# Optimization experiments

Hardware: AMD Instinct MI355X
Metric: run time of the kernel (lower is better)

Reference implementation:

```python
"""Hybrid bidirectional encoder trunk: DEPTH layers, each made of three sandwich-normalised sub-layers.

  1. parallel head-group token mixer: one combined input projection whose columns are partitioned
     among (A) windowed grouped-query softmax attention (+-128 tokens, banded 128-blocks, learned
     per-head sink logit, shared T5 relative-position bias), (B) bidirectional chunked gated linear
     attention (GLA, low-rank forget gate, per-head group norm, swish output gate) and (C) a centred
     width-4 depthwise conv followed by a bidirectional Griffin RG-LRU with a GeLU gate branch;
     head-group outputs are concatenated and sent through one output projection.
  2. cross-attention (4 heads) from the sequence into 256 fixed memory tokens.
  3. dense squared-ReLU MLP (hidden 4*D_MODEL).
Inputs : x (BATCH, SEQ, D_MODEL) float32, mem (BATCH, 256, D_MODEL) float32, plus per-layer weights.
Output : (BATCH, SEQ, D_MODEL).
"""
import math
import jax, jax.numpy as jnp
from jax import lax
import numpy as np

D_MODEL = 2048
BATCH = 4
SEQ = 2048
DEPTH = 4

MEM_LEN = 256
A_HEAD_DIM = 128
A_HEADS = D_MODEL // 256
A_KV_HEADS = A_HEADS // 4
A_GROUP = A_HEADS // A_KV_HEADS
WINDOW = 128
BLOCK = 128
N_BUCKETS = 32
MAX_DISTANCE = 128
B_HEADS = D_MODEL // 512
B_KEY_DIM = 64
B_VAL_DIM = 128
GATE_RANK = 16
GATE_TAU = 16.0
GLA_CHUNK = 16
C_WIDTH = D_MODEL // 4
C_BLOCKS = 4
C_BLOCK_DIM = C_WIDTH // C_BLOCKS
CONV_WIDTH = 4
CONV_LEFT = 2
LRU_C = 8.0
X_HEADS = 4
X_HEAD_DIM = D_MODEL // X_HEADS
D_FF = 4 * D_MODEL
EPS = 1e-6
NEG_INF = -1e30

A_Q = A_HEADS * A_HEAD_DIM
A_KV = A_KV_HEADS * A_HEAD_DIM
B_QK = B_HEADS * B_KEY_DIM
B_V = B_HEADS * B_VAL_DIM
SPLIT_SIZES = (A_Q, A_KV, A_KV, B_QK, B_QK, B_V, B_V, GATE_RANK, GATE_RANK, C_WIDTH, C_WIDTH)
D_IN = sum(SPLIT_SIZES)
D_MIX = A_Q + B_V + C_WIDTH


def rmsnorm(x, g):
    xf = x.astype(jnp.float32)
    y = xf * lax.rsqrt(jnp.mean(jnp.square(xf), axis=-1, keepdims=True) + EPS)
    return (y * g.astype(jnp.float32)).astype(x.dtype)


def t5_bucket(rel):
    nb = N_BUCKETS // 2
    max_exact = nb // 2
    ret = jnp.where(rel > 0, nb, 0)
    n = jnp.abs(rel)
    nf = jnp.maximum(n, 1).astype(jnp.float32)
    large = max_exact + (jnp.log(nf / max_exact) / math.log(MAX_DISTANCE / max_exact)
                         * (nb - max_exact)).astype(jnp.int32)
    large = jnp.minimum(large, nb - 1)
    return ret + jnp.where(n < max_exact, n, large)


def windowed_gqa(q, k, v, rel_table, sink):
    bsz, seq = q.shape[:2]
    nblk = seq // BLOCK
    qb = q.reshape(bsz, nblk, BLOCK, A_KV_HEADS, A_GROUP, A_HEAD_DIM)

    def band(t):
        tp = jnp.pad(t, ((0, 0), (BLOCK, BLOCK), (0, 0), (0, 0)))
        tp = tp.reshape(bsz, nblk + 2, BLOCK, A_KV_HEADS, A_HEAD_DIM)
        return jnp.concatenate([tp[:, :-2], tp[:, 1:-1], tp[:, 2:]], axis=2)

    kb, vb = band(k), band(v)
    s = jnp.einsum('bnqhgd,bnkhd->bnhgqk', qb, kb).astype(jnp.float32) * (A_HEAD_DIM ** -0.5)
    qi = jnp.arange(BLOCK)[:, None]
    kj = jnp.arange(3 * BLOCK)[None, :]
    rel = kj - BLOCK - qi
    bias = rel_table.astype(jnp.float32)[t5_bucket(rel)]
    bias = jnp.transpose(bias, (2, 0, 1)).reshape(A_KV_HEADS, A_GROUP, BLOCK, 3 * BLOCK)
    kpos = jnp.arange(nblk)[:, None] * BLOCK + jnp.arange(3 * BLOCK)[None, :] - BLOCK
    valid = (jnp.abs(rel) <= WINDOW)[None] & ((kpos >= 0) & (kpos < seq))[:, None, :]
    s = jnp.where(valid[None, :, None, None], s + bias, NEG_INF)
    sink_col = jnp.broadcast_to(sink.astype(jnp.float32).reshape(A_KV_HEADS, A_GROUP, 1, 1),
                                s.shape[:-1] + (1,))
    p = jax.nn.softmax(jnp.concatenate([s, sink_col], axis=-1), axis=-1)[..., :-1]
    o = jnp.einsum('bnhgqk,bnkhd->bnqhgd', p.astype(v.dtype), vb)
    return o.reshape(bsz, seq, A_Q)


def gla_chunked(q, k, v, log_a, inclusive):
    bsz, nh, seq, dk = q.shape
    dv = v.shape[-1]
    nc = seq // GLA_CHUNK
    q = q.reshape(bsz, nh, nc, GLA_CHUNK, dk)
    k = k.reshape(bsz, nh, nc, GLA_CHUNK, dk)
    log_a = log_a.reshape(bsz, nh, nc, GLA_CHUNK, dk)
    v = v.reshape(bsz, nh, nc, GLA_CHUNK, dv)
    b = jnp.cumsum(log_a, axis=3)
    idx = jnp.arange(GLA_CHUNK)
    mask = (idx[:, None] >= idx[None, :]) if inclusive else (idx[:, None] > idx[None, :])
    m3 = mask[:, :, None]
    diff = b[:, :, :, :, None, :] - b[:, :, :, None, :, :]
    decay = jnp.where(m3, jnp.exp(jnp.where(m3, diff, 0.0)), 0.0)
    attn = jnp.einsum('bhnid,bhnjd,bhnijd->bhnij', q, k, decay)
    o = jnp.einsum('bhnij,bhnjd->bhnid', attn, v)
    b_last = b[:, :, :, -1, :]
    u = jnp.einsum('bhncd,bhnce->bhnde', k * jnp.exp(b_last[:, :, :, None, :] - b), v)

    def step(state, xs):
        dec, un = xs
        return dec[..., None] * state + un, state

    s0 = jnp.zeros((bsz, nh, dk, dv), jnp.float32)
    _, s_prev = lax.scan(step, s0, (jnp.moveaxis(jnp.exp(b_last), 2, 0), jnp.moveaxis(u, 2, 0)))
    s_prev = jnp.moveaxis(s_prev, 0, 2)
    o = o + jnp.einsum('bhncd,bhnde->bhnce', q * jnp.exp(b), s_prev)
    return o.reshape(bsz, nh, seq, dv)


def gla_mixer(q, k, v, g, zf, zb, w2f, b2f, w2b, b2b, gn):
    bsz, seq = q.shape[:2]
    f32 = jnp.float32

    def heads(t, d):
        return t.astype(f32).reshape(bsz, seq, B_HEADS, d).transpose(0, 2, 1, 3)

    qh = heads(q, B_KEY_DIM) * (B_KEY_DIM ** -0.5)
    kh = heads(k, B_KEY_DIM)
    vh = heads(v, B_VAL_DIM)
    la_f = heads(jax.nn.log_sigmoid(zf.astype(f32) @ w2f.astype(f32) + b2f.astype(f32)) / GATE_TAU, B_KEY_DIM)
    la_b = heads(jax.nn.log_sigmoid(zb.astype(f32) @ w2b.astype(f32) + b2b.astype(f32)) / GATE_TAU, B_KEY_DIM)
    o_f = gla_chunked(qh, kh, vh, la_f, True)
    flip = lambda t: jnp.flip(t, axis=2)
    o_b = flip(gla_chunked(flip(qh), flip(kh), flip(vh), flip(la_b), False))
    o = o_f + o_b
    o = o * lax.rsqrt(jnp.mean(jnp.square(o), axis=-1, keepdims=True) + EPS)
    o = o.transpose(0, 2, 1, 3).reshape(bsz, seq, B_V) * gn.astype(f32)
    return (o * jax.nn.silu(g.astype(f32))).astype(q.dtype)


def linear_scan(a, u, reverse):
    def combine(l, r):
        return (l[0] * r[0], r[0] * l[1] + r[1])
    _, h = lax.associative_scan(combine, (a, u), reverse=reverse, axis=1)
    return h


def rglru_mixer(xc, y, conv_w, conv_b, w_a, b_a, w_x, b_x, lam):
    bsz, seq, _ = xc.shape
    f32 = jnp.float32
    xp = jnp.pad(xc, ((0, 0), (CONV_LEFT, CONV_WIDTH - 1 - CONV_LEFT), (0, 0)))
    xconv = sum(xp[:, j:j + seq] * conv_w[j] for j in range(CONV_WIDTH)) + conv_b
    xf = xconv.astype(f32)
    xblk = xf.reshape(bsz, seq, C_BLOCKS, C_BLOCK_DIM)
    r = jax.nn.sigmoid(jnp.einsum('btgi,sgij->sbtgj', xblk, w_a.astype(f32)).reshape(2, bsz, seq, C_WIDTH)
                       + b_a.astype(f32)[:, None, None])
    i = jax.nn.sigmoid(jnp.einsum('btgi,sgij->sbtgj', xblk, w_x.astype(f32)).reshape(2, bsz, seq, C_WIDTH)
                       + b_x.astype(f32)[:, None, None])
    log_a = -LRU_C * r * jax.nn.softplus(-lam.astype(f32))[:, None, None]
    a = jnp.exp(log_a)
    u = jnp.sqrt(-jnp.expm1(2.0 * log_a)) * (i * xf[None])
    h = linear_scan(a[0], u[0], False) + linear_scan(a[1], u[1], True)
    return (h * jax.nn.gelu(y.astype(f32))).astype(xc.dtype)


def cross_attention(xn, memn, wq, wk, wv, wo):
    bsz, seq, _ = xn.shape
    mlen = memn.shape[1]
    q = (xn @ wq).reshape(bsz, seq, X_HEADS, X_HEAD_DIM)
    k = (memn @ wk).reshape(bsz, mlen, X_HEADS, X_HEAD_DIM)
    v = (memn @ wv).reshape(bsz, mlen, X_HEADS, X_HEAD_DIM)
    s = jnp.einsum('bthd,bmhd->bhtm', q, k).astype(jnp.float32) * (X_HEAD_DIM ** -0.5)
    p = jax.nn.softmax(s, axis=-1)
    o = jnp.einsum('bhtm,bmhd->bthd', p.astype(v.dtype), v).reshape(bsz, seq, D_MODEL)
    return o @ wo


def setup_inputs(seed: int = 0) -> dict:
    key = jax.random.key(seed)
    ks = jax.random.split(key, 32)
    f32 = jnp.float32
    L = DEPTH

    def nrm(k, shape, scale):
        return jax.random.normal(k, shape, f32) * scale

    def gain(k, shape):
        return 1.0 + 0.05 * jax.random.normal(k, shape, f32)

    a_init = jax.random.uniform(ks[17], (L, 2, C_WIDTH), f32, 0.9, 0.999) ** (1.0 / LRU_C)
    lru_lambda = jnp.log(a_init) - jnp.log1p(-a_init)
    return {
        'x': nrm(ks[0], (BATCH, SEQ, D_MODEL), 1.0),
        'mem': nrm(ks[1], (BATCH, MEM_LEN, D_MODEL), 1.0),
        'rel_bias': nrm(ks[2], (N_BUCKETS, A_HEADS), 0.5),
        'w_in': nrm(ks[3], (L, D_MODEL, D_IN), D_MODEL ** -0.5),
        'w_out': nrm(ks[4], (L, D_MIX, D_MODEL), D_MIX ** -0.5),
        'attn_sink': nrm(ks[5], (L, A_HEADS), 0.5),
        'gla_w2_f': nrm(ks[6], (L, GATE_RANK, B_QK), GATE_RANK ** -0.5),
        'gla_b2_f': nrm(ks[7], (L, B_QK), 0.1),
        'gla_w2_b': nrm(ks[8], (L, GATE_RANK, B_QK), GATE_RANK ** -0.5),
        'gla_b2_b': nrm(ks[9], (L, B_QK), 0.1),
        'gla_norm': gain(ks[10], (L, B_V)),
        'conv_w': nrm(ks[11], (L, CONV_WIDTH, C_WIDTH), CONV_WIDTH ** -0.5),
        'conv_b': nrm(ks[12], (L, C_WIDTH), 0.02),
        'lru_wa': nrm(ks[13], (L, 2, C_BLOCKS, C_BLOCK_DIM, C_BLOCK_DIM), C_BLOCK_DIM ** -0.5),
        'lru_ba': nrm(ks[14], (L, 2, C_WIDTH), 0.1),
        'lru_wx': nrm(ks[15], (L, 2, C_BLOCKS, C_BLOCK_DIM, C_BLOCK_DIM), C_BLOCK_DIM ** -0.5),
        'lru_bx': nrm(ks[16], (L, 2, C_WIDTH), 0.1),
        'lru_lambda': lru_lambda,
        'xq': nrm(ks[18], (L, D_MODEL, D_MODEL), D_MODEL ** -0.5),
        'xk': nrm(ks[19], (L, D_MODEL, D_MODEL), D_MODEL ** -0.5),
        'xv': nrm(ks[20], (L, D_MODEL, D_MODEL), D_MODEL ** -0.5),
        'xo': nrm(ks[21], (L, D_MODEL, D_MODEL), D_MODEL ** -0.5),
        'w_up': nrm(ks[22], (L, D_MODEL, D_FF), D_MODEL ** -0.5),
        'w_down': nrm(ks[23], (L, D_FF, D_MODEL), D_FF ** -0.5),
        'norm_mix_pre': gain(ks[24], (L, D_MODEL)),
        'norm_mix_post': gain(ks[25], (L, D_MODEL)),
        'norm_mem': gain(ks[26], (L, D_MODEL)),
        'norm_x_pre': gain(ks[27], (L, D_MODEL)),
        'norm_x_post': gain(ks[28], (L, D_MODEL)),
        'norm_ff_pre': gain(ks[29], (L, D_MODEL)),
        'norm_ff_post': gain(ks[30], (L, D_MODEL)),
    }


def reference(x, mem, rel_bias, w_in, w_out, attn_sink, gla_w2_f, gla_b2_f, gla_w2_b, gla_b2_b,
              gla_norm, conv_w, conv_b, lru_wa, lru_ba, lru_wx, lru_bx, lru_lambda,
              xq, xk, xv, xo, w_up, w_down, norm_mix_pre, norm_mix_post, norm_mem,
              norm_x_pre, norm_x_post, norm_ff_pre, norm_ff_post):
    bsz, seq, _ = x.shape
    offsets = np.cumsum(SPLIT_SIZES)[:-1].tolist()
    for l in range(DEPTH):
        h = rmsnorm(x, norm_mix_pre[l])
        aq, ak, av, bq, bk, bv, bg, zf, zb, cx, cy = jnp.split(h @ w_in[l], offsets, axis=-1)
        oa = windowed_gqa(aq.reshape(bsz, seq, A_HEADS, A_HEAD_DIM),
                          ak.reshape(bsz, seq, A_KV_HEADS, A_HEAD_DIM),
                          av.reshape(bsz, seq, A_KV_HEADS, A_HEAD_DIM),
                          rel_bias, attn_sink[l])
        ob = gla_mixer(bq, bk, bv, bg, zf, zb, gla_w2_f[l], gla_b2_f[l], gla_w2_b[l], gla_b2_b[l], gla_norm[l])
        oc = rglru_mixer(cx, cy, conv_w[l], conv_b[l], lru_wa[l], lru_ba[l], lru_wx[l], lru_bx[l], lru_lambda[l])
        mixed = jnp.concatenate([oa, ob.astype(oa.dtype), oc.astype(oa.dtype)], axis=-1) @ w_out[l]
        x = x + rmsnorm(mixed, norm_mix_post[l])
        h = rmsnorm(x, norm_x_pre[l])
        memn = rmsnorm(mem, norm_mem[l])
        x = x + rmsnorm(cross_attention(h, memn, xq[l], xk[l], xv[l], xo[l]), norm_x_post[l])
        h = rmsnorm(x, norm_ff_pre[l])
        ff = jnp.square(jax.nn.relu(h @ w_up[l])) @ w_down[l]
        x = x + rmsnorm(ff, norm_ff_post[l])
    return x
```

## Files before the change

### kernel.hip

```cpp
#include <hip/hip_runtime.h>
#include <cstdint>
#include <cstdio>

__device__ __forceinline__ float lane_xor_f(float v, int mask, int lane) { return __builtin_bit_cast(float, __builtin_amdgcn_ds_bpermute((lane ^ mask) << 2, __builtin_bit_cast(int, v))); }
namespace pg8 {
#define PG8_LAS __attribute__((address_space(3)))
typedef unsigned short bf16_t;
typedef short bf16x8 __attribute__((ext_vector_type(8)));
typedef float f32x4 __attribute__((ext_vector_type(4)));
typedef unsigned u32x4 __attribute__((ext_vector_type(4)));
constexpr int BM = 256, BK = 64, HALF = 128, HTB = HALF * BK * 2  , STAGE_BYTES = 8 * HTB, NXCD = 8, WGM = 8;

__host__ __device__ __forceinline__ int lds_byte(int r, int c) { const int st = (r >> 4) * 2 + (c >> 5), rr = r & 15, cc = c & 31, ob = rr * 64 + cc * 2; return st * 1024 + (ob ^ (((ob >> 9) & 1) << 5)); }
__host__ __device__ __forceinline__ void stage_rc(int b, int& R, int& C) { const int st = b / 1024, sb = b % 1024, swz = sb ^ (((sb >> 9) & 1) << 5); R = (st >> 1) * 16 + swz / 64; C = (st & 1) * 32 + (swz % 64) / 2; }
__host__ __device__ __forceinline__ int perm32(int rho) { const int n = rho >> 4, i = rho & 15; return 8 * (i >> 2) + 4 * n + (i & 3); }

struct Unit { int pm, pn, om, on, kind; };
struct Gemm { const bf16_t* A; const bf16_t* Bt; int M, N, K; };

struct StaticOrder {
    int nM, nN, nwg, G, c;
    __host__ __device__ void init(int M, int N, int G_, int c_) { nM = M / BM; nN = N / BM; nwg = nM * nN; G = G_; c = c_; }
    __host__ __device__ bool next(int i, Unit& u) const {
        const long L = (long)i * G + c; if (L >= nwg) return false;
        int wgid = (int)L; { const int q = nwg / NXCD, r = nwg % NXCD, xcd = wgid % NXCD, off = wgid / NXCD; wgid = (xcd < r ? xcd * (q + 1) : r * (q + 1) + (xcd - r) * q) + off; }
        const int nig = WGM * nN, gid = wgid / nig, fm = gid * WGM, gsz = (nM - fm) < WGM ? (nM - fm) : WGM;
        u.pm = fm + ((wgid % nig) % gsz); u.pn = (wgid % nig) / gsz; u.om = u.pm; u.on = u.pn; u.kind = 0; return true;
    }
    __device__ __forceinline__ void a_ready(const Unit&) const {}
    __device__ __forceinline__ void done(const Unit&) const {}
};
struct KvOrder {
    int G, c, NL, l0, memn_p0, memn_ps, xk_p0, xv_p0, w_ps;
    __host__ __device__ bool next(int i, Unit& u) const {
        const long L = (long)i * G + c; if (L >= (long)NL * 64) return false;
        const int l = (int)L / 64, r = (int)L % 64;
        if (r < 32) { const int pm = r & 3, pn = r >> 2; u.kind = 0; u.pm = memn_p0 + l * memn_ps + pm; u.pn = xk_p0 + l * w_ps + pn; u.om = (l0 + l) * 4 + pm; u.on = pn; }
        else { const int q = r - 32, pm = q & 7, pn = q >> 3; u.kind = 1; u.pm = xv_p0 + l * w_ps + pm; u.pn = memn_p0 + l * memn_ps + pn; u.om = (l0 + l) * 8 + pm; u.on = pn; }
        return true;
    }
    __device__ __forceinline__ void a_ready(const Unit&) const {}
    __device__ __forceinline__ void done(const Unit&) const {}
};

__device__ __forceinline__ unsigned cvt_pk_bf16(float lo, float hi) { unsigned r; asm volatile("v_cvt_pk_bf16_f32 %0, %1, %2" : "=v"(r) : "v"(lo), "v"(hi)); return r; }

template <int ACT  > struct EpiBf16 {
    static constexpr bool PERM = true, AFTER_DRAIN = false;
    bf16_t* O; int ldc; bf16_t* O1; int ldc1; const float* rs;
    __device__ __forceinline__ void operator()(const f32x4 (&acc)[2][2][4][2], const Unit& u, int wr, int wc, int fr, int fq) const {
        bf16_t* base = u.kind ? O1 : O; const int ld = u.kind ? ldc1 : ldc;
        const int row0 = u.om * BM + wr * 64 + fr, col0 = u.on * BM + wc * 32 + 8 * fq;
#pragma unroll
        for (int ai = 0; ai < 2; ++ai)
#pragma unroll
            for (int m = 0; m < 4; ++m) { bf16_t* rowp = base + (size_t)(row0 + ai * HALF + m * 16) * ld + col0;
                const float sc = rs ? rs[row0 + ai * HALF + m * 16] : 1.f;
#pragma unroll
                for (int bj = 0; bj < 2; ++bj) { f32x4 v0 = acc[ai][bj][m][0] * sc, v1 = acc[ai][bj][m][1] * sc;
                    if (ACT == 1) {
#pragma unroll
                        for (int j = 0; j < 4; ++j) { const float a = fmaxf(v0[j], 0.f), b = fmaxf(v1[j], 0.f); v0[j] = a * a; v1[j] = b * b; } }
                    u32x4 w; w.x = cvt_pk_bf16(v0[0], v0[1]); w.y = cvt_pk_bf16(v0[2], v0[3]); w.z = cvt_pk_bf16(v1[0], v1[1]); w.w = cvt_pk_bf16(v1[2], v1[3]);
                    *(u32x4*)(rowp + bj * HALF) = w; } }
    }
};
struct EpiF32 {
    static constexpr bool PERM = false, AFTER_DRAIN = false;
    float* C; int ldc;
    __device__ __forceinline__ void operator()(const f32x4 (&acc)[2][2][4][2], const Unit& u, int wr, int wc, int fr, int fq) const {
        const int row0 = u.om * BM + wr * 64 + fr, col0 = u.on * BM + wc * 32 + 4 * fq;
#pragma unroll
        for (int ai = 0; ai < 2; ++ai)
#pragma unroll
            for (int m = 0; m < 4; ++m) { float* rowp = C + (size_t)(row0 + ai * HALF + m * 16) * ldc + col0;
#pragma unroll
                for (int bj = 0; bj < 2; ++bj)
#pragma unroll
                    for (int n = 0; n < 2; ++n) *(f32x4*)(rowp + bj * HALF + n * 16) = acc[ai][bj][m][n]; }
    }
};

template <class Epi, class Sched, bool ALIGN_EPI = false, bool SP2 = false>
__device__ __forceinline__ void gemm_phase(PG8_LAS unsigned char* lds, const Gemm g, const Sched& S, const Epi& E, const int tid_in) {
    int tid_ = tid_in; asm volatile("" : "+v"(tid_));
    const int tid = tid_, wid = __builtin_amdgcn_readfirstlane(tid >> 6), lane = tid & 63, wr = wid >> 2, wc = wid & 3, fr = lane & 15, fq = lane >> 4;
    const int K = g.K, nt = K / BK;
    unsigned voffA[2], voffB[2];
#pragma unroll
    for (int i = 0; i < 2; ++i) { int R, C; stage_rc(tid * 16 + i * 8192, R, C); const int Rb = Epi::PERM ? ((R & ~31) + perm32(R & 31)) : R;
        voffA[i] = (unsigned)(R * K + C) * 2u; voffB[i] = (unsigned)(Rb * K + C) * 2u; }
    const size_t kstep = (size_t)(BK * 2);
    const size_t hstep = (size_t)HALF * K * 2;
    const size_t tstep = 2 * hstep;
    const unsigned ldsw = (unsigned)wid * 1024u;
    const int aoff = lds_byte(wr * 64 + fr, fq * 8), boff = lds_byte(wc * 32 + fr, fq * 8);
#define PG8_SA(b, h) (((b) * 2 + (h)) * HTB)
#define PG8_SB(b, h) ((4 + (b) * 2 + (h)) * HTB)
#define PG8_STAGE(bufoff, gbase, voff) do { _Pragma("unroll") for (int _i = 0; _i < 2; ++_i) \
        __builtin_amdgcn_global_load_lds((const unsigned*)((const char*)(gbase) + (voff)[_i]), (PG8_LAS unsigned*)(lds + (bufoff) + ldsw + _i * 8192), 16, 0, 0); } while (0)
#define PG8_LDA(dst, b, h) do { _Pragma("unroll") for (int m = 0; m < 4; ++m) _Pragma("unroll") for (int k = 0; k < 2; ++k) dst[m][k] = *(const PG8_LAS bf16x8*)(lds + PG8_SA(b, h) + aoff + m * 2048 + k * 1024); } while (0)
#define PG8_LDB(dst, b, h) do { _Pragma("unroll") for (int n = 0; n < 2; ++n) _Pragma("unroll") for (int k = 0; k < 2; ++k) dst[n][k] = *(const PG8_LAS bf16x8*)(lds + PG8_SB(b, h) + boff + n * 2048 + k * 1024); } while (0)
#define PG8_MMA(ai, bj, At, Bt) do { __builtin_amdgcn_s_setprio(1); _Pragma("unroll") for (int m = 0; m < 4; ++m) _Pragma("unroll") for (int n = 0; n < 2; ++n) _Pragma("unroll") for (int k = 0; k < 2; ++k) \
        acc[ai][bj][m][n] = __builtin_amdgcn_mfma_f32_16x16x32_bf16(Bt[n][k], At[m][k], acc[ai][bj][m][n], 0, 0, 0); __builtin_amdgcn_s_setprio(0); } while (0)
#define PG8_WAIT_V(n) asm volatile("s_waitcnt vmcnt(" #n ")" ::: "memory")
#define PG8_WAIT_L(n) asm volatile("s_waitcnt lgkmcnt(" #n ")" ::: "memory")
#define PG8_BAR __builtin_amdgcn_s_barrier()
#define PG8_SCHED __builtin_amdgcn_sched_barrier(0)
    Unit cur, nxt; int ui = 0;
    if (!S.next(0, cur)) return;
    f32x4 acc[2][2][4][2];
#pragma unroll
    for (int a = 0; a < 2; ++a)
#pragma unroll
        for (int b = 0; b < 2; ++b)
#pragma unroll
            for (int m = 0; m < 4; ++m)
#pragma unroll
                for (int n = 0; n < 2; ++n) acc[a][b][m][n] = (f32x4){0.f, 0.f, 0.f, 0.f};
    bf16x8 At[4][2], B0[2][2], B1[2][2];
    const char* cA = (const char*)g.A + (size_t)cur.pm * tstep; const char* cB = (const char*)g.Bt + (size_t)cur.pn * tstep;
    S.a_ready(cur);
    if constexpr (SP2) {
        PG8_STAGE(PG8_SB(0, 0), cB, voffB); PG8_STAGE(PG8_SB(0, 1), cB + hstep, voffB); PG8_STAGE(PG8_SA(0, 0), cA, voffA); PG8_STAGE(PG8_SA(0, 1), cA + hstep, voffA);
        if (wr == 1) PG8_BAR;
        PG8_WAIT_V(2); PG8_BAR;
        PG8_STAGE(PG8_SB(1, 0), cB + kstep, voffB); PG8_STAGE(PG8_SA(1, 0), cA + kstep, voffA); PG8_STAGE(PG8_SB(1, 1), cB + hstep + kstep, voffB);
        PG8_WAIT_V(6); PG8_BAR;
    } else {
        PG8_STAGE(PG8_SB(0, 0), cB, voffB); PG8_STAGE(PG8_SA(0, 0), cA, voffA); PG8_STAGE(PG8_SB(0, 1), cB + hstep, voffB); PG8_STAGE(PG8_SA(0, 1), cA + hstep, voffA);
        if (wr == 1) PG8_BAR;
        PG8_WAIT_V(4); PG8_BAR;
        PG8_STAGE(PG8_SB(1, 0), cB + kstep, voffB); PG8_STAGE(PG8_SA(1, 0), cA + kstep, voffA); PG8_STAGE(PG8_SB(1, 1), cB + hstep + kstep, voffB);
        PG8_WAIT_V(6); PG8_BAR;
    }
    for (;;) {
        const bool has_next = S.next(ui + 1, nxt);
        const char* nA = has_next ? (const char*)g.A + (size_t)nxt.pm * tstep : cA; const char* nB = has_next ? (const char*)g.Bt + (size_t)nxt.pn * tstep : cB;
        for (int t = 0; t < nt; t += 2) {
            const bool last = (t == nt - 2);
            const char* a1 = cA + (size_t)(t + 1) * kstep;
            const char* a2 = last ? nA : cA + (size_t)(t + 2) * kstep; const char* b2 = last ? nB : cB + (size_t)(t + 2) * kstep;
            const char* a3 = a2 + kstep; const char* b3 = b2 + kstep;
            if (last && has_next) S.a_ready(nxt);
            if constexpr (SP2) {
            PG8_LDB(B0, 0, 0); PG8_LDB(B1, 0, 1); PG8_SCHED; PG8_LDA(At, 0, 0); PG8_STAGE(PG8_SA(1, 1), a1 + hstep, voffA);
            PG8_WAIT_V(8); PG8_WAIT_L(0); PG8_BAR; PG8_MMA(0, 0, At, B0); PG8_MMA(0, 1, At, B1); PG8_BAR; PG8_SCHED;
            PG8_LDA(At, 0, 1); PG8_STAGE(PG8_SB(0, 0), b2, voffB); PG8_STAGE(PG8_SB(0, 1), b2 + hstep, voffB); PG8_STAGE(PG8_SA(0, 0), a2, voffA);
            PG8_WAIT_V(8); PG8_WAIT_L(0); PG8_BAR; PG8_MMA(1, 0, At, B0); PG8_MMA(1, 1, At, B1); PG8_BAR; PG8_SCHED;
            PG8_LDB(B0, 1, 0); PG8_LDB(B1, 1, 1); PG8_SCHED; PG8_LDA(At, 1, 0); PG8_STAGE(PG8_SA(0, 1), a2 + hstep, voffA);
            PG8_WAIT_V(8); PG8_WAIT_L(0); PG8_BAR; PG8_MMA(0, 0, At, B0); PG8_MMA(0, 1, At, B1); PG8_BAR; PG8_SCHED;
            PG8_LDA(At, 1, 1); PG8_STAGE(PG8_SB(1, 0), b3, voffB); PG8_STAGE(PG8_SB(1, 1), b3 + hstep, voffB); PG8_STAGE(PG8_SA(1, 0), a3, voffA);
            PG8_WAIT_V(8); PG8_WAIT_L(0); PG8_BAR; PG8_MMA(1, 0, At, B0); PG8_MMA(1, 1, At, B1); PG8_BAR; PG8_SCHED;
            } else {
            PG8_LDB(B0, 0, 0); PG8_SCHED; PG8_LDA(At, 0, 0); PG8_STAGE(PG8_SA(1, 1), a1 + hstep, voffA);
            PG8_WAIT_L(8); PG8_BAR; PG8_WAIT_L(0); PG8_MMA(0, 0, At, B0); PG8_BAR; PG8_SCHED;
            PG8_LDB(B1, 0, 1); PG8_STAGE(PG8_SB(0, 0), b2, voffB);
            PG8_BAR; PG8_WAIT_L(0); PG8_MMA(0, 1, At, B1); PG8_BAR;
            PG8_LDA(At, 0, 1); PG8_STAGE(PG8_SA(0, 0), a2, voffA);
            PG8_BAR; PG8_WAIT_L(0); PG8_MMA(1, 0, At, B0); PG8_BAR; PG8_SCHED;
            PG8_STAGE(PG8_SB(0, 1), b2 + hstep, voffB);
            PG8_WAIT_V(6); PG8_BAR; PG8_MMA(1, 1, At, B1); PG8_BAR;
            PG8_LDB(B0, 1, 0); PG8_SCHED; PG8_LDA(At, 1, 0); PG8_STAGE(PG8_SA(0, 1), a2 + hstep, voffA);
            PG8_WAIT_L(8); PG8_BAR; PG8_WAIT_L(0); PG8_MMA(0, 0, At, B0); PG8_BAR; PG8_SCHED;
            PG8_LDB(B1, 1, 1); PG8_STAGE(PG8_SB(1, 0), b3, voffB);
            PG8_BAR; PG8_WAIT_L(0); PG8_MMA(0, 1, At, B1); PG8_BAR;
            PG8_LDA(At, 1, 1); PG8_STAGE(PG8_SA(1, 0), a3, voffA);
            PG8_BAR; PG8_WAIT_L(0); PG8_MMA(1, 0, At, B0); PG8_BAR; PG8_SCHED;
            PG8_STAGE(PG8_SB(1, 1), b3 + hstep, voffB);
            PG8_WAIT_V(6); PG8_BAR; PG8_MMA(1, 1, At, B1); PG8_BAR;
            }
        }
        if constexpr (ALIGN_EPI) { if (wr == 0) PG8_BAR; }
        if constexpr (!Epi::AFTER_DRAIN) { E(acc, cur, wr, wc, fr, fq); S.done(cur); }
        if (!has_next) break;
#pragma unroll
        for (int a = 0; a < 2; ++a)
#pragma unroll
            for (int b = 0; b < 2; ++b)
#pragma unroll
                for (int m = 0; m < 4; ++m)
#pragma unroll
                    for (int n = 0; n < 2; ++n) acc[a][b][m][n] = (f32x4){0.f, 0.f, 0.f, 0.f};
        cur = nxt; cA = nA; cB = nB; ++ui;
        if constexpr (ALIGN_EPI) { if (wr == 1) PG8_BAR; }
    }
    PG8_WAIT_V(0);
    if constexpr (!ALIGN_EPI) { if (wr == 0) PG8_BAR; }
    PG8_BAR;
    if constexpr (Epi::AFTER_DRAIN) { E.fused(acc, cur, wr, wc, fr, fq, lds, wid, lane); S.done(cur); }
#undef PG8_SA
#undef PG8_SB
#undef PG8_STAGE
#undef PG8_LDA
#undef PG8_LDB
#undef PG8_MMA
#undef PG8_WAIT_V
#undef PG8_WAIT_L
#undef PG8_BAR
#undef PG8_SCHED
}
}

constexpr int D = 2048, BATCH = 4, SEQ = 2048, DEPTH = 4, M = BATCH * SEQ, MEM_LEN = 256, MM = BATCH * MEM_LEN;
constexpr int DIN = 4128, DFF = 8192;
constexpr int O_AQ = 0, O_AK = 1024, O_AV = 1280, O_BQ = 1536, O_BK = 1792, O_BV = 2048, O_BG = 2560, O_ZF = 3072, O_ZB = 3088, O_CX = 3104, O_CY = 3616;
constexpr int NPB = 4096;
constexpr int PB_CX = 3072, PB_CY = 3584;
constexpr float EPS = 1e-6f;
constexpr int NWAVES = 8, NTHREADS = 512;

#ifndef PROBE_REP
#define PROBE_REP 0
#endif
#ifndef NWL
#define NWL 4
#endif
constexpr size_t MiB = 1u << 20;
constexpr size_t WS_CTL = 0, CTL_ZERO_BYTES = 1 * MiB;
constexpr size_t WS_W = 1 * MiB, WL_BYTES = 121 * MiB;
constexpr size_t WL_IN = 0, WL_OUT = 16 * MiB, WL_XQ = 24 * MiB, WL_XK = 32 * MiB, WL_XV = 40 * MiB, WL_XO = 48 * MiB, WL_UP = 56 * MiB, WL_DOWN = 88 * MiB, WL_Z = 120 * MiB, WL_LRUG = 120 * MiB + 256 * 1024;
constexpr size_t WS_XN = WS_W + NWL * WL_BYTES;
constexpr size_t WS_MEMN = WS_XN + 32 * MiB;
constexpr size_t WS_KX = WS_MEMN + 16 * MiB;
constexpr size_t WS_VT = WS_KX + 16 * MiB;
constexpr size_t WS_Y = WS_VT + 16 * MiB;
constexpr size_t WS_Z = WS_Y + 64 * MiB;
constexpr size_t WS_BIG = WS_Z + 1 * MiB;
constexpr size_t WS_PB = WS_BIG;
constexpr size_t WS_MIX = WS_BIG + 64 * MiB;
constexpr size_t WS_GLAU = WS_BIG + 96 * MiB;
constexpr size_t WS_MISC = WS_BIG + 128 * MiB;
constexpr size_t WS_H = WS_BIG;
constexpr size_t WS_Q = WS_BIG, WS_O = WS_BIG + 32 * MiB;
constexpr size_t WS_LRU = WS_BIG + 136 * MiB;
constexpr size_t WS_END = WS_LRU + 24 * MiB;
constexpr int CW_TMO = 0, CW_BAR = 4096;

constexpr int RING_OFF = 0, RING_BYTES = 131072, SCR_BYTES = 143360;
constexpr int LDSCTL_OFF = SCR_BYTES, MISC_OFF = LDSCTL_OFF + 320;
constexpr int LDS_BYTES = 147456;

#define GAS __attribute__((address_space(1)))
#define LAS __attribute__((address_space(3)))
typedef unsigned short bf16;
typedef unsigned v4u __attribute__((ext_vector_type(4)));
typedef unsigned v2u __attribute__((ext_vector_type(2)));
typedef float f32x4 __attribute__((ext_vector_type(4)));
typedef short bf16x8 __attribute__((ext_vector_type(8)));
typedef short s16x4 __attribute__((ext_vector_type(4)));
#define LDS_WAIT() asm volatile("s_waitcnt lgkmcnt(0)" ::: "memory")
#define VM_WAIT() asm volatile("s_waitcnt vmcnt(0)" ::: "memory")
__device__ __forceinline__ unsigned f2bf(float f) { unsigned u = __builtin_bit_cast(unsigned, f); return (u + 0x7fffu + ((u >> 16) & 1u)) >> 16; }
__device__ __forceinline__ unsigned pk2(float lo, float hi) { return f2bf(lo) | (f2bf(hi) << 16); }
__device__ __forceinline__ float bf2f(unsigned short b) { return __builtin_bit_cast(float, (unsigned)b << 16); }
__device__ __forceinline__ float wave_sum(float v, int lane) {
#pragma unroll
    for (int o = 1; o < 64; o <<= 1) v += lane_xor_f(v, o, lane);
    return v;
}
__device__ __forceinline__ float wave_max(float v, int lane) {
#pragma unroll
    for (int o = 1; o < 64; o <<= 1) v = fmaxf(v, lane_xor_f(v, o, lane));
    return v;
}
__device__ __forceinline__ float sigmoidf_(float x) { return __builtin_amdgcn_rcpf(1.f + __builtin_amdgcn_exp2f(-1.4426950408889634f * x)); }
__device__ __forceinline__ float softplusf_(float x) { return fmaxf(x, 0.f) + 0.6931471805599453f * __builtin_amdgcn_logf(1.f + __builtin_amdgcn_exp2f(-1.4426950408889634f * fabsf(x))); }
__device__ __forceinline__ float gelu_tanh(float x) { return x * sigmoidf_(1.5957691216057308f * (x + 0.044715f * x * x * x)); }
__device__ __forceinline__ int t5_bucket(int rel) {
    const int ret = rel > 0 ? 16 : 0; const int n = rel < 0 ? -rel : rel;
    if (n < 8) return ret + n;
    int k = 0; while (k < 7 && (64 << (k + 1)) <= n * n) ++k;
    return ret + 8 + k;
}

struct Frame {
    LAS unsigned char* lds;
    int tid, lane, wave, G, bx;
};

__device__ __forceinline__ void p0_transpose_item(const float* W, int K, int N, int c0, bf16* WT, int r0, int nblk, const float* gk, LAS float* scr, int item, int lane) {
    const int kb = item / nblk, nb = item % nblk, k0 = 64 * kb, n0 = 32 * nb;
    const int c = lane & 7;
    f32x4 g0 = {1.f, 1.f, 1.f, 1.f}, g1 = {1.f, 1.f, 1.f, 1.f};
    if (gk) { g0 = *(const GAS f32x4*)(gk + k0 + 8 * c); g1 = *(const GAS f32x4*)(gk + k0 + 8 * c + 4); }
    f32x4 wv[8];
#pragma unroll
    for (int i = 0; i < 8; ++i) wv[i] = *(const GAS f32x4*)(W + (size_t)(k0 + 8 * i + (lane >> 3)) * N + c0 + n0 + 4 * (lane & 7));
#pragma unroll
    for (int i = 0; i < 8; ++i) { LAS float* d = scr + (8 * i + (lane >> 3)) * 33 + 4 * (lane & 7); d[0] = wv[i].x; d[1] = wv[i].y; d[2] = wv[i].z; d[3] = wv[i].w; }
    LDS_WAIT(); asm volatile("" ::: "memory");
#pragma unroll
    for (int j = 0; j < 4; ++j) { const int n = (lane >> 3) + 8 * j; const LAS float* s = scr + (8 * c) * 33 + n;
        v4u o; o.x = pk2(s[0 * 33] * g0.x, s[1 * 33] * g0.y); o.y = pk2(s[2 * 33] * g0.z, s[3 * 33] * g0.w); o.z = pk2(s[4 * 33] * g1.x, s[5 * 33] * g1.y); o.w = pk2(s[6 * 33] * g1.z, s[7 * 33] * g1.w);
        *(GAS v4u*)(WT + (size_t)(r0 + n0 + n) * K + k0 + 8 * c) = o; }
    LDS_WAIT(); asm volatile("" ::: "memory");
}
struct ConvSeg { const float* W; int K, N, c0, ncols; bf16* WT; int r0; const float* gain; };
__device__ __forceinline__ int seg_items(const ConvSeg& s) { return (s.K / 64) * (s.ncols / 32); }

__device__ __forceinline__ void norm_row(int lane, const float* src, const float* g, bf16* xn, float* copy_dst) {
    const GAS f32x4* xr = (const GAS f32x4*)src + lane; const GAS f32x4* gr = (const GAS f32x4*)g + lane;
    f32x4 v[8]; float s = 0.f;
#pragma unroll
    for (int j = 0; j < 8; ++j) { v[j] = xr[64 * j]; s += (v[j].x * v[j].x + v[j].y * v[j].y) + (v[j].z * v[j].z + v[j].w * v[j].w); }
    const float r = rsqrtf(wave_sum(s, lane) * (1.f / D) + EPS);
    GAS v2u* o8 = (GAS v2u*)xn + lane;
#pragma unroll
    for (int j = 0; j < 8; ++j) { const f32x4 gg = gr[64 * j]; v2u w; w.x = pk2(v[j].x * r * gg.x, v[j].y * r * gg.y); w.y = pk2(v[j].z * r * gg.z, v[j].w * r * gg.w); o8[64 * j] = w;
        if (copy_dst) ((GAS f32x4*)copy_dst + lane)[64 * j] = v[j]; }
}
__device__ __forceinline__ void init_row(int lane, const float* x, bf16* xb, float* rs) {
    const GAS f32x4* xr = (const GAS f32x4*)x; GAS v4u* ob = (GAS v4u*)xb;
    float s = 0.f;
#pragma unroll
    for (int j = 0; j < 4; ++j) { const int ch = lane + 64 * j; const f32x4 a = xr[2 * ch], b = xr[2 * ch + 1];
        s += (a.x * a.x + a.y * a.y) + (a.z * a.z + a.w * a.w) + (b.x * b.x + b.y * b.y) + (b.z * b.z + b.w * b.w);
        v4u w; w.x = pk2(a.x, a.y); w.y = pk2(a.z, a.w); w.z = pk2(b.x, b.y); w.w = pk2(b.z, b.w); ob[ch] = w; }
    s = wave_sum(s, lane);
    if (lane == 0) *rs = rsqrtf(s * (1.f / D) + EPS);
}
__device__ __forceinline__ void resid_row(int lane, bf16* xb, const bf16* y, const float* g1, float* rs, float* outf) {
    GAS v4u* xr = (GAS v4u*)xb; const GAS v4u* yr = (const GAS v4u*)y; const GAS f32x4* gr = (const GAS f32x4*)g1;
    v4u xv[4], yv[4]; float s = 0.f;
#pragma unroll
    for (int j = 0; j < 4; ++j) { const int ch = lane + 64 * j; xv[j] = xr[ch]; yv[j] = yr[ch]; }
#pragma unroll
    for (int j = 0; j < 4; ++j) { const unsigned yy[4] = {yv[j].x, yv[j].y, yv[j].z, yv[j].w};
#pragma unroll
        for (int e = 0; e < 4; ++e) { const float a = bf2f((unsigned short)(yy[e] & 0xffffu)), b = bf2f((unsigned short)(yy[e] >> 16)); s += a * a + b * b; } }
    const float r = rsqrtf(wave_sum(s, lane) * (1.f / D) + EPS);
    float s2 = 0.f;
#pragma unroll
    for (int j = 0; j < 4; ++j) { const int ch = lane + 64 * j; const f32x4 ga = gr[2 * ch], gb = gr[2 * ch + 1];
        const float gg[8] = {ga.x, ga.y, ga.z, ga.w, gb.x, gb.y, gb.z, gb.w};
        const unsigned yy[4] = {yv[j].x, yv[j].y, yv[j].z, yv[j].w}, xx[4] = {xv[j].x, xv[j].y, xv[j].z, xv[j].w};
        float xn[8];
#pragma unroll
        for (int e = 0; e < 4; ++e) {
            xn[2 * e] = bf2f((unsigned short)(xx[e] & 0xffffu)) + bf2f((unsigned short)(yy[e] & 0xffffu)) * r * gg[2 * e];
            xn[2 * e + 1] = bf2f((unsigned short)(xx[e] >> 16)) + bf2f((unsigned short)(yy[e] >> 16)) * r * gg[2 * e + 1];
            s2 += xn[2 * e] * xn[2 * e] + xn[2 * e + 1] * xn[2 * e + 1]; }
        v4u w; w.x = pk2(xn[0], xn[1]); w.y = pk2(xn[2], xn[3]); w.z = pk2(xn[4], xn[5]); w.w = pk2(xn[6], xn[7]); xr[ch] = w;
        if (outf) { GAS f32x4* of = (GAS f32x4*)outf; of[2 * ch] = (f32x4){xn[0], xn[1], xn[2], xn[3]}; of[2 * ch + 1] = (f32x4){xn[4], xn[5], xn[6], xn[7]}; } }
    s2 = wave_sum(s2, lane);
    if (lane == 0) *rs = rsqrtf(s2 * (1.f / D) + EPS);
}
template <int NR>
__device__ __forceinline__ void resid_rows(int lane, bf16* xb0, const bf16* y0, size_t stride_el, const float* g1, float* rs0, size_t rs_stride, float* outf0) {
    v4u xv[NR][4], yv[NR][4];
#pragma unroll
    for (int i = 0; i < NR; ++i)
#pragma unroll
        for (int j = 0; j < 4; ++j) { const int ch = lane + 64 * j; xv[i][j] = ((const GAS v4u*)(xb0 + i * stride_el))[ch]; yv[i][j] = ((const GAS v4u*)(y0 + i * stride_el))[ch]; }
    f32x4 ga[4], gb[4];
#pragma unroll
    for (int j = 0; j < 4; ++j) { const int ch = lane + 64 * j; ga[j] = ((const GAS f32x4*)g1)[2 * ch]; gb[j] = ((const GAS f32x4*)g1)[2 * ch + 1]; }
#pragma unroll
    for (int i = 0; i < NR; ++i) {
        float s = 0.f;
#pragma unroll
        for (int j = 0; j < 4; ++j) { const unsigned yy[4] = {yv[i][j].x, yv[i][j].y, yv[i][j].z, yv[i][j].w};
#pragma unroll
            for (int e = 0; e < 4; ++e) { const float a = bf2f((unsigned short)(yy[e] & 0xffffu)), b = bf2f((unsigned short)(yy[e] >> 16)); s += a * a + b * b; } }
        const float r = rsqrtf(wave_sum(s, lane) * (1.f / D) + EPS);
        float s2 = 0.f;
        GAS v4u* xr = (GAS v4u*)(xb0 + i * stride_el);
#pragma unroll
        for (int j = 0; j < 4; ++j) { const int ch = lane + 64 * j;
            const float gg[8] = {ga[j].x, ga[j].y, ga[j].z, ga[j].w, gb[j].x, gb[j].y, gb[j].z, gb[j].w};
            const unsigned yy[4] = {yv[i][j].x, yv[i][j].y, yv[i][j].z, yv[i][j].w}, xx[4] = {xv[i][j].x, xv[i][j].y, xv[i][j].z, xv[i][j].w};
            float xn[8];
#pragma unroll
            for (int e = 0; e < 4; ++e) {
                xn[2 * e] = bf2f((unsigned short)(xx[e] & 0xffffu)) + bf2f((unsigned short)(yy[e] & 0xffffu)) * r * gg[2 * e];
                xn[2 * e + 1] = bf2f((unsigned short)(xx[e] >> 16)) + bf2f((unsigned short)(yy[e] >> 16)) * r * gg[2 * e + 1];
                s2 += xn[2 * e] * xn[2 * e] + xn[2 * e + 1] * xn[2 * e + 1]; }
            v4u w; w.x = pk2(xn[0], xn[1]); w.y = pk2(xn[2], xn[3]); w.z = pk2(xn[4], xn[5]); w.w = pk2(xn[6], xn[7]); xr[ch] = w;
            if (outf0) { GAS f32x4* of = (GAS f32x4*)(outf0 + i * stride_el); of[2 * ch] = (f32x4){xn[0], xn[1], xn[2], xn[3]}; of[2 * ch + 1] = (f32x4){xn[4], xn[5], xn[6], xn[7]}; } }
        s2 = wave_sum(s2, lane);
        if (lane == 0) rs0[i * rs_stride] = rsqrtf(s2 * (1.f / D) + EPS);
    }
}
__device__ __forceinline__ void zgemm(const Frame& F, const bf16* XN, const bf16* WZ, const float* RS, float* Z) {
    const int lane = F.lane, g = lane >> 4, c = lane & 15, w = F.wave, kq = w & 3;
    LAS f32x4* red = (LAS f32x4*)F.lds;
    for (int rb = F.bx; rb < M / 32; rb += F.G) {
        const int rt = rb * 2 + (w >> 2);
        const bf16* ap = XN + (size_t)(rt * 16 + c) * D + kq * 512 + g * 8;
        const bf16* b0 = WZ + (size_t)c * D + kq * 512 + g * 8; const bf16* b1p = WZ + (size_t)(16 + c) * D + kq * 512 + g * 8;
        f32x4 acc0 = {0.f, 0.f, 0.f, 0.f}, acc1 = {0.f, 0.f, 0.f, 0.f};
#pragma unroll 8
        for (int ks = 0; ks < 16; ++ks) { const bf16x8 a = *(const GAS bf16x8*)(ap + ks * 32), x = *(const GAS bf16x8*)(b0 + ks * 32), y = *(const GAS bf16x8*)(b1p + ks * 32);
            acc0 = __builtin_amdgcn_mfma_f32_16x16x32_bf16(a, x, acc0, 0, 0, 0); acc1 = __builtin_amdgcn_mfma_f32_16x16x32_bf16(a, y, acc1, 0, 0, 0); }
        __syncthreads();
        red[(w * 2 + 0) * 64 + lane] = acc0; red[(w * 2 + 1) * 64 + lane] = acc1;
        __syncthreads();
        if (kq == 0) {
#pragma unroll
            for (int ct = 0; ct < 2; ++ct) { f32x4 s = red[(w * 2 + ct) * 64 + lane];
#pragma unroll
                for (int q = 1; q < 4; ++q) s += red[((w + q) * 2 + ct) * 64 + lane];
#pragma unroll
                for (int r = 0; r < 4; ++r) { const int m = rt * 16 + 4 * g + r; Z[(size_t)m * 32 + ct * 16 + c] = s[r] * RS[m]; } }
        }
    }
}

#define XB_TMO      128
#define XB_XCNT(j)  (256  + 64 * (j))
#define XB_XSUB(j)  (1280 + 64 * (j))
#define XB_XGEN(j)  (2304 + 64 * (j))
#define XB_TOP      3328
#define XB_TOPGEN   3392
#define XCD_BAR_WORDS 3456
#define XB_SPIN_CAP (1u << 18)
#define LAS __attribute__((address_space(3)))

__device__ __forceinline__ unsigned xb_ld(unsigned* p)              { return __hip_atomic_load(p, __ATOMIC_RELAXED, __HIP_MEMORY_SCOPE_AGENT); }
__device__ __forceinline__ unsigned xb_add(unsigned* p, unsigned v) { return __hip_atomic_fetch_add(p, v, __ATOMIC_RELAXED, __HIP_MEMORY_SCOPE_AGENT); }
__device__ __forceinline__ unsigned xb_xcc_id() { return (unsigned)__builtin_amdgcn_s_getreg((3 << 11) | 20) & 0xFu; }
#define XB_SPIN(cond, bar) do { unsigned _sp = 0; while (cond) { __builtin_amdgcn_s_sleep(1); \
    if ((++_sp & 255u) == 0u) { if (xb_ld(&(bar)[XB_TMO])) break; if (_sp > XB_SPIN_CAP) { atomicAdd(&(bar)[XB_TMO], 1u); break; } } } } while (0)

struct XcdBarrier {
    unsigned* bar; unsigned x;
    volatile LAS unsigned* st;
};

__device__ __forceinline__ XcdBarrier xcd_barrier_post(unsigned* bar, volatile LAS unsigned* st) {
    XcdBarrier b; b.bar = bar; b.x = xb_xcc_id(); b.st = st;
    if (threadIdx.x == 0) (void)xb_add(&bar[XB_XCNT(b.x)], 1u);
    return b;
}
__device__ __forceinline__ void xcd_barrier_complete(unsigned* bar, unsigned x, unsigned& nloc, unsigned& nx) {
    const unsigned G = gridDim.x * gridDim.y * gridDim.z;
    unsigned sum, cnt, mine, sp = 0u;
    for (;;) {
        sum = 0u; cnt = 0u; mine = 0u;
#pragma unroll
        for (unsigned j = 0; j < 16; ++j) { const unsigned c = xb_ld(&bar[XB_XCNT(j)]); sum += c; cnt += (c > 0u) ? 1u : 0u; mine = (j == x) ? c : mine; }
        if (sum == G) break;
        __builtin_amdgcn_s_sleep(1);
        if ((++sp & 255u) == 0u) { if (xb_ld(&bar[XB_TMO])) break; if (sp > XB_SPIN_CAP) { atomicAdd(&bar[XB_TMO], 1u); break; } }
    }
    nloc = mine > 0u ? mine : 1u; nx = cnt > 0u ? cnt : 1u;
}

__device__ __forceinline__ void xcd_barrier(const XcdBarrier& b) {
    asm volatile("s_waitcnt vmcnt(0)" ::: "memory");
    __syncthreads();
    if (threadIdx.x == 0) {
        unsigned* bar = b.bar;
        __builtin_amdgcn_s_waitcnt(0);
        unsigned nloc = b.st[0], nx = b.st[1];
        if (nloc == 0u) { xcd_barrier_complete(bar, b.x, nloc, nx); b.st[0] = nloc; b.st[1] = nx; }
        const unsigned old = xb_add(&bar[XB_XSUB(b.x)], 1u);
        const unsigned gen = old / nloc;
        if (old + 1u == (gen + 1u) * nloc) {
            __builtin_amdgcn_fence(__ATOMIC_RELEASE, "agent");
            asm volatile("s_waitcnt vmcnt(0)" ::: "memory");
            const unsigned og = xb_add(&bar[XB_TOP], 1u);
            const unsigned tg = og / nx;
            if (og + 1u == (tg + 1u) * nx) xb_add(&bar[XB_TOPGEN], 1u);
            else XB_SPIN(xb_ld(&bar[XB_TOPGEN]) == tg, bar);
            __builtin_amdgcn_fence(__ATOMIC_ACQUIRE, "agent");
            xb_add(&bar[XB_XGEN(b.x)], 1u);
            asm volatile("s_waitcnt vmcnt(0)" ::: "memory");
        } else {
            XB_SPIN(xb_ld(&bar[XB_XGEN(b.x)]) == gen, bar);
            __builtin_amdgcn_fence(__ATOMIC_ACQUIRE, "agent");
            asm volatile("s_waitcnt vmcnt(0)" ::: "memory");
        }
    }
    __syncthreads();
}
constexpr size_t MISC_DEC = 3 * MiB;
constexpr int GL_Z = 0, GL_TF = 8192, GL_TB = 10240, GL_VI = 12288, GL_A = 30720, GL_B = 39936, GL_P = 49152, GL_SI = 58368, GL_OF = 76800, GL_VS = 288;
__device__ __forceinline__ bf16x8 tr_frag(LAS unsigned char* p, int stride4) {
    const s16x4 lo = __builtin_amdgcn_ds_read_tr16_b64_v4i16((LAS s16x4*)p);
    const s16x4 hi = __builtin_amdgcn_ds_read_tr16_b64_v4i16((LAS s16x4*)(p + stride4));
    return __builtin_shufflevector(lo, hi, 0, 1, 2, 3, 4, 5, 6, 7);
}
struct GlaW { float wf[16], wb[16], bfv, bbv; };
__device__ __forceinline__ void gla_load_w(GlaW& W, int k, int h, const float* __restrict__ w2f, const float* __restrict__ b2f, const float* __restrict__ w2b, const float* __restrict__ b2b) {
#pragma unroll
    for (int r = 0; r < 16; ++r) { W.wf[r] = w2f[r * 256 + h * 64 + k]; W.wb[r] = w2b[r * 256 + h * 64 + k]; }
    W.bfv = b2f[h * 64 + k]; W.bbv = b2b[h * 64 + k];
}
__device__ __forceinline__ void gla_gates(const Frame& F, const f32x4 zreg, const GlaW& W, float (&cf)[8], float (&cb)[8], float& totf, float& totb) {
    LAS float* ZS = (LAS float*)(F.lds + GL_Z); LAS float* TF = (LAS float*)(F.lds + GL_TF); LAS float* TB = (LAS float*)(F.lds + GL_TB);
    const int tid = F.tid, k = tid & 63, tg = F.wave;
    ((LAS f32x4*)ZS)[tid] = zreg;
    __syncthreads();
#pragma unroll
    for (int i = 0; i < 8; ++i) { const int t = tg * 8 + i; float af = W.bfv, ab = W.bbv;
#pragma unroll
        for (int r = 0; r < 16; ++r) { af += ZS[t * 32 + r] * W.wf[r]; ab += ZS[t * 32 + 16 + r] * W.wb[r]; }
        cf[i] = -softplusf_(-af) * 0.0625f; cb[i] = -softplusf_(-ab) * 0.0625f; }
#pragma unroll
    for (int i = 1; i < 8; ++i) cf[i] += cf[i - 1];
#pragma unroll
    for (int i = 6; i >= 0; --i) cb[i] += cb[i + 1];
    TF[tg * 64 + k] = cf[7]; TB[tg * 64 + k] = cb[0];
    __syncthreads();
    float ef = 0.f, eb = 0.f; totf = 0.f; totb = 0.f;
#pragma unroll
    for (int g2 = 0; g2 < 8; ++g2) { const float a = TF[g2 * 64 + k], bq = TB[g2 * 64 + k]; totf += a; totb += bq; ef += (g2 < tg) ? a : 0.f; eb += (g2 > tg) ? bq : 0.f; }
#pragma unroll
    for (int i = 0; i < 8; ++i) { cf[i] += ef; cb[i] += eb; }
}
__device__ __forceinline__ void gla_load_v(const Frame& F, const bf16* __restrict__ PB, size_t m0, int h, v4u (&vr)[2]) {
#pragma unroll
    for (int i = 0; i < 2; ++i) { const int ch = F.tid + NTHREADS * i, row = ch >> 4, col = ch & 15; vr[i] = *(const GAS v4u*)(PB + (m0 + row) * NPB + O_BV + h * 128 + col * 8); }
}
__device__ __forceinline__ void gla_store_v(const Frame& F, const v4u (&vr)[2]) {
    LAS unsigned char* VI = F.lds + GL_VI;
#pragma unroll
    for (int i = 0; i < 2; ++i) { const int ch = F.tid + NTHREADS * i, row = ch >> 4, col = ch & 15; *(LAS v4u*)(VI + row * GL_VS + col * 16) = vr[i]; }
}
__device__ __forceinline__ void gla_u_phase(const Frame& F, const bf16* __restrict__ PB, const float* __restrict__ Z, const float* __restrict__ w2f, const float* __restrict__ b2f,
                                            const float* __restrict__ w2b, const float* __restrict__ b2b, float* __restrict__ U, float* __restrict__ DEC) {
    const int tid = F.tid, lane = F.lane, g = lane >> 4, c = lane & 15, w = F.wave, k = tid & 63, tg = F.wave;
    LAS unsigned char* VI = F.lds + GL_VI;
    GlaW W; int h_loaded = -1;
    for (int unit = F.bx; unit < BATCH * 4 * 32; unit += F.G) {
        const int b = unit >> 7, h = (unit >> 5) & 3, n = unit & 31;
        const size_t m0 = (size_t)b * SEQ + n * 64;
        if (h != h_loaded) { gla_load_w(W, k, h, w2f, b2f, w2b, b2b); h_loaded = h; }
        const f32x4 zreg = ((const GAS f32x4*)(Z + m0 * 32))[tid];
        unsigned short kraw[8];
#pragma unroll
        for (int i = 0; i < 8; ++i) kraw[i] = PB[(m0 + tg * 8 + i) * NPB + O_BK + h * 64 + k];
        v4u vr[2]; gla_load_v(F, PB, m0, h, vr);
        __syncthreads();
        float cf[8], cb[8], totf, totb;
        gla_gates(F, zreg, W, cf, cb, totf, totb);
#pragma unroll
        for (int i = 0; i < 8; ++i) { const int t = tg * 8 + i; const float kk = bf2f(kraw[i]);
            *(LAS unsigned short*)(F.lds + GL_A + t * 144 + k * 2) = (unsigned short)f2bf(kk * __expf(totf - cf[i]));
            *(LAS unsigned short*)(F.lds + GL_B + t * 144 + k * 2) = (unsigned short)f2bf(kk * __expf(totb - cb[i])); }
        const size_t ub = (size_t)(b * 4 + h) * 32 + n;
        if (tg == 0) { DEC[ub * 64 + k] = __expf(totf); DEC[(ub + 512) * 64 + k] = __expf(totb); }
        gla_store_v(F, vr);
        __syncthreads();
        bf16x8 vf[2];
#pragma unroll
        for (int ts = 0; ts < 2; ++ts) vf[ts] = tr_frag(VI + (32 * ts + 8 * g + (c >> 2)) * GL_VS + (16 * w + 4 * (c & 3)) * 2, 4 * GL_VS);
#pragma unroll
        for (int d = 0; d < 2; ++d) {
            LAS unsigned char* KS = F.lds + (d ? GL_B : GL_A);
            float* Ud = U + (ub + (size_t)d * 512) * 8192;
#pragma unroll
            for (int kt = 0; kt < 4; ++kt) {
                f32x4 acc = {0.f, 0.f, 0.f, 0.f};
#pragma unroll
                for (int ts = 0; ts < 2; ++ts) { const bf16x8 af = tr_frag(KS + (32 * ts + 8 * g + (c >> 2)) * 144 + (16 * kt + 4 * (c & 3)) * 2, 4 * 144);
                    acc = __builtin_amdgcn_mfma_f32_16x16x32_bf16(vf[ts], af, acc, 0, 0, 0); }
                *(GAS f32x4*)(Ud + (16 * kt + c) * 128 + 16 * w + 4 * g) = acc;
            }
        }
    }
}
__device__ __forceinline__ void gla_state_phase(const Frame& F, float* __restrict__ U, const float* __restrict__ DEC) {
    typedef float f32x2 __attribute__((ext_vector_type(2)));
    for (int id = F.bx * NTHREADS + F.tid; id < 32 * 64 * 64; id += F.G * NTHREADS) {
        const int seq = id >> 12, k = (id >> 6) & 63, e2 = id & 63, d = seq >> 4, bh = seq & 15;
        GAS f32x2* p0 = (GAS f32x2*)(U + ((size_t)d * 512 + bh * 32) * 8192 + k * 128) + e2;
        const float* d0 = DEC + ((size_t)d * 512 + bh * 32) * 64 + k;
        f32x2 u[32]; float dc[32];
#pragma unroll
        for (int n = 0; n < 32; ++n) { u[n] = p0[(size_t)n * 4096]; dc[n] = d0[n * 64]; }
        f32x2 S = {0.f, 0.f};
        if (d == 0) {
#pragma unroll
            for (int n = 0; n < 32; ++n) { const f32x2 t = u[n]; u[n] = S; S = S * dc[n] + t; }
        } else {
#pragma unroll
            for (int n = 31; n >= 0; --n) { const f32x2 t = u[n]; u[n] = S; S = S * dc[n] + t; }
        }
#pragma unroll
        for (int n = 0; n < 32; ++n) p0[(size_t)n * 4096] = u[n];
    }
}
__device__ __forceinline__ void gla_o_phase(const Frame& F, const bf16* __restrict__ PB, const float* __restrict__ Z, const float* __restrict__ w2f, const float* __restrict__ b2f,
                                            const float* __restrict__ w2b, const float* __restrict__ b2b, const float* __restrict__ U, const float* __restrict__ gn, bf16* __restrict__ MIX) {
    const int tid = F.tid, lane = F.lane, g = lane >> 4, c = lane & 15, w = F.wave, k = tid & 63, tg = F.wave;
    LAS unsigned char* VI = F.lds + GL_VI; LAS unsigned char* QI = F.lds + GL_A; LAS unsigned char* KI = F.lds + GL_B; LAS unsigned char* PI = F.lds + GL_P; LAS unsigned char* SI = F.lds + GL_SI;
    LAS float* OF = (LAS float*)(F.lds + GL_OF);
    GlaW W; int h_loaded = -1;
    for (int unit = F.bx; unit < BATCH * 4 * 32; unit += F.G) {
        const int b = unit >> 7, h = (unit >> 5) & 3, n = unit & 31;
        const size_t m0 = (size_t)b * SEQ + n * 64;
        const size_t ub = (size_t)(b * 4 + h) * 32 + n;
        if (h != h_loaded) { gla_load_w(W, k, h, w2f, b2f, w2b, b2b); h_loaded = h; }
        const f32x4 zreg = ((const GAS f32x4*)(Z + m0 * 32))[tid];
        unsigned short qraw[8], kraw[8];
#pragma unroll
        for (int i = 0; i < 8; ++i) { qraw[i] = PB[(m0 + tg * 8 + i) * NPB + O_BQ + h * 64 + k]; kraw[i] = PB[(m0 + tg * 8 + i) * NPB + O_BK + h * 64 + k]; }
        v4u vr[2]; gla_load_v(F, PB, m0, h, vr);
        f32x4 sreg[2][4];
#pragma unroll
        for (int d = 0; d < 2; ++d) { const GAS f32x4* sp = (const GAS f32x4*)(U + (ub + (size_t)d * 512) * 8192 + (tid >> 3) * 128 + (tid & 7) * 16);
#pragma unroll
            for (int q4 = 0; q4 < 4; ++q4) sreg[d][q4] = sp[q4]; }
        const v4u g0 = *(const GAS v4u*)(PB + (m0 + (tid >> 3)) * NPB + O_BG + h * 128 + (tid & 7) * 16), g1 = *(const GAS v4u*)(PB + (m0 + (tid >> 3)) * NPB + O_BG + h * 128 + (tid & 7) * 16 + 8);
        __syncthreads();
        float cf[8], cb[8], totf, totb;
        gla_gates(F, zreg, W, cf, cb, totf, totb);
        float qv[8], kv[8];
#pragma unroll
        for (int i = 0; i < 8; ++i) { qv[i] = bf2f(qraw[i]) * 0.125f; kv[i] = bf2f(kraw[i]); }
        gla_store_v(F, vr);
        f32x4 acc[4];
#pragma unroll
        for (int tt = 0; tt < 4; ++tt) acc[tt] = (f32x4){0.f, 0.f, 0.f, 0.f};
#pragma unroll
        for (int d = 0; d < 2; ++d) {
            __syncthreads();
#pragma unroll
            for (int i = 0; i < 8; ++i) { const int t = tg * 8 + i; const float cc = d ? cb[i] : cf[i];
                *(LAS unsigned short*)(QI + t * 144 + k * 2) = (unsigned short)f2bf(qv[i] * __expf(cc));
                *(LAS unsigned short*)(KI + t * 144 + k * 2) = (unsigned short)f2bf(kv[i] * __expf(-cc)); }
            {   const int row = tid >> 3, c16 = (tid & 7) * 16;
                const f32x4 s0 = sreg[d][0], s1 = sreg[d][1], s2 = sreg[d][2], s3 = sreg[d][3];
                v4u o0, o1; o0.x = pk2(s0.x, s0.y); o0.y = pk2(s0.z, s0.w); o0.z = pk2(s1.x, s1.y); o0.w = pk2(s1.z, s1.w); o1.x = pk2(s2.x, s2.y); o1.y = pk2(s2.z, s2.w); o1.z = pk2(s3.x, s3.y); o1.w = pk2(s3.z, s3.w);
                *(LAS v4u*)(SI + row * GL_VS + c16 * 2) = o0; *(LAS v4u*)(SI + row * GL_VS + c16 * 2 + 16) = o1; }
            __syncthreads();
#pragma unroll
            for (int q2 = 0; q2 < 2; ++q2) {
                const int id = 2 * w + q2, tt = id >> 2, jt = id & 3;
                f32x4 p = {0.f, 0.f, 0.f, 0.f};
#pragma unroll
                for (int ks = 0; ks < 2; ++ks) { const bf16x8 a = *(const LAS bf16x8*)(QI + (16 * tt + c) * 144 + ks * 64 + g * 16), bb = *(const LAS bf16x8*)(KI + (16 * jt + c) * 144 + ks * 64 + g * 16);
                    p = __builtin_amdgcn_mfma_f32_16x16x32_bf16(a, bb, p, 0, 0, 0); }
#pragma unroll
                for (int r = 0; r < 4; ++r) { const int t = 16 * tt + 4 * g + r, j = 16 * jt + c; const bool keep = d ? (j > t) : (j <= t);
                    *(LAS unsigned short*)(PI + t * 144 + j * 2) = (unsigned short)f2bf(keep ? p[r] : 0.f); }
            }
            __syncthreads();
            bf16x8 vf[2], sf[2];
#pragma unroll
            for (int s2 = 0; s2 < 2; ++s2) { vf[s2] = tr_frag(VI + (32 * s2 + 8 * g + (c >> 2)) * GL_VS + (16 * w + 4 * (c & 3)) * 2, 4 * GL_VS);
                sf[s2] = tr_frag(SI + (32 * s2 + 8 * g + (c >> 2)) * GL_VS + (16 * w + 4 * (c & 3)) * 2, 4 * GL_VS); }
#pragma unroll
            for (int tt = 0; tt < 4; ++tt)
#pragma unroll
                for (int s2 = 0; s2 < 2; ++s2) { const bf16x8 pa = *(const LAS bf16x8*)(PI + (16 * tt + c) * 144 + s2 * 64 + g * 16), qa = *(const LAS bf16x8*)(QI + (16 * tt + c) * 144 + s2 * 64 + g * 16);
                    acc[tt] = __builtin_amdgcn_mfma_f32_16x16x32_bf16(pa, vf[s2], acc[tt], 0, 0, 0);
                    acc[tt] = __builtin_amdgcn_mfma_f32_16x16x32_bf16(qa, sf[s2], acc[tt], 0, 0, 0); }
        }
#pragma unroll
        for (int tt = 0; tt < 4; ++tt)
#pragma unroll
            for (int r = 0; r < 4; ++r) OF[(16 * tt + 4 * g + r) * 132 + 16 * w + c] = acc[tt][r];
        __syncthreads();
        {   const int t = tid >> 3, c16 = (tid & 7) * 16;
            float o[16]; float ss = 0.f;
#pragma unroll
            for (int e = 0; e < 16; ++e) { o[e] = OF[t * 132 + c16 + e]; ss += o[e] * o[e]; }
            ss += lane_xor_f(ss, 1, lane); ss += lane_xor_f(ss, 2, lane); ss += lane_xor_f(ss, 4, lane);
            const float rs = rsqrtf(ss * (1.f / 128.f) + EPS);
            const unsigned gg[8] = {g0.x, g0.y, g0.z, g0.w, g1.x, g1.y, g1.z, g1.w};
            unsigned oo[8];
#pragma unroll
            for (int e = 0; e < 8; ++e) { const float ga = bf2f((unsigned short)(gg[e] & 0xffffu)), gb = bf2f((unsigned short)(gg[e] >> 16));
                oo[e] = pk2(o[2 * e] * rs * gn[h * 128 + c16 + 2 * e] * (ga * sigmoidf_(ga)), o[2 * e + 1] * rs * gn[h * 128 + c16 + 2 * e + 1] * (gb * sigmoidf_(gb))); }
            v4u o0, o1; o0.x = oo[0]; o0.y = oo[1]; o0.z = oo[2]; o0.w = oo[3]; o1.x = oo[4]; o1.y = oo[5]; o1.z = oo[6]; o1.w = oo[7];
            *(GAS v4u*)(MIX + (m0 + t) * D + 1024 + h * 128 + c16) = o0; *(GAS v4u*)(MIX + (m0 + t) * D + 1024 + h * 128 + c16 + 8) = o1;
        }
    }
}
constexpr int LRU_LD = 132;
constexpr size_t MISC_CAR_A = 0, MISC_CAR_H = 1 * MiB, MISC_CIN = 2 * MiB, MISC_RS = 4 * MiB;
__device__ __forceinline__ void lru_phase(const Frame& F, const bf16* __restrict__ PB, const bf16* __restrict__ LRUG, const float* __restrict__ cw, const float* __restrict__ cb,
                                          const float* __restrict__ ba, const float* __restrict__ bx, const float* __restrict__ lam, float* __restrict__ CAR_A, float* __restrict__ CAR_H,
                                          bf16* __restrict__ LS, bf16* __restrict__ LPF, bf16* __restrict__ LPB) {
    LAS float* XF = (LAS float*)(F.lds);
    LAS float* AS = (LAS float*)(F.lds + 33792);
    LAS float* US = (LAS float*)(F.lds + 2 * 33792);
    LAS unsigned char* XB = F.lds + 3 * 33792;
    LAS unsigned short* PT = (LAS unsigned short*)(F.lds + 3 * 33792 + 17408);
    const int tid = F.tid, lane = F.lane, g4 = lane >> 4, c = lane & 15, w = F.wave;
    const bool g_const = (F.G & 3) == 0;
    int g_loaded = -1;
    bf16x8 waf[2][4], wxf[2][4]; float bav[2], bxv[2], spv[2], w0[4], w1[4], cb0 = 0.f, cb1 = 0.f;
    for (int unit = F.bx; unit < BATCH * 32 * 4; unit += F.G) {
        const int b = unit >> 7, n = (unit >> 2) & 31, g = unit & 3, t0 = n * 64;
        if (!g_const || g != g_loaded) {
            const int j = 16 * w + c, chj = g * 128 + j;
#pragma unroll
            for (int s = 0; s < 2; ++s) {
                const bf16* wap = LRUG + ((size_t)((s * 2 + 0) * 4 + g) * 128 + j) * 128 + g4 * 8;
                const bf16* wxp = LRUG + ((size_t)((s * 2 + 1) * 4 + g) * 128 + j) * 128 + g4 * 8;
#pragma unroll
                for (int ks = 0; ks < 4; ++ks) { waf[s][ks] = *(const GAS bf16x8*)(wap + ks * 32); wxf[s][ks] = *(const GAS bf16x8*)(wxp + ks * 32); }
                bav[s] = ba[s * 512 + chj]; bxv[s] = bx[s * 512 + chj]; spv[s] = softplusf_(-lam[s * 512 + chj]);
            }
            const int ch = g * 128 + 2 * (tid & 63);
#pragma unroll
            for (int jj = 0; jj < 4; ++jj) { w0[jj] = cw[jj * 512 + ch]; w1[jj] = cw[jj * 512 + ch + 1]; }
            cb0 = cb[ch]; cb1 = cb[ch + 1];
            g_loaded = g;
        }
        __syncthreads();
        {
            const int ch2 = tid & 63, tb = (tid >> 6) * 8, ch = g * 128 + 2 * ch2;
            const float b0 = cb0, b1 = cb1;
            float x0[11], x1[11];
#pragma unroll
            for (int i = 0; i < 11; ++i) { const int t = t0 + tb - 2 + i; unsigned v = 0u; if (t >= 0 && t < SEQ) v = *(const GAS unsigned*)(PB + (size_t)(b * SEQ + t) * NPB + PB_CX + ch);
                x0[i] = bf2f((unsigned short)(v & 0xffffu)); x1[i] = bf2f((unsigned short)(v >> 16)); }
#pragma unroll
            for (int r = 0; r < 8; ++r) { float y0 = b0, y1 = b1;
#pragma unroll
                for (int j = 0; j < 4; ++j) { y0 += x0[r + j] * w0[j]; y1 += x1[r + j] * w1[j]; }
                XF[(tb + r) * LRU_LD + 2 * ch2] = y0; XF[(tb + r) * LRU_LD + 2 * ch2 + 1] = y1;
                *(LAS unsigned*)(XB + (tb + r) * 272 + ch2 * 4) = pk2(y0, y1); }
        }
        __syncthreads();
#pragma unroll
        for (int s = 0; s < 2; ++s) {
            if (s == 1) {
                const int t = tid >> 3, c16 = (tid & 7) * 16; const size_t m = (size_t)b * SEQ + t0 + t;
                const v4u p0 = *(const LAS v4u*)(PT + t * 128 + c16), p1 = *(const LAS v4u*)(PT + t * 128 + c16 + 8);
                *(GAS v4u*)(LPF + m * 512 + g * 128 + c16) = p0; *(GAS v4u*)(LPF + m * 512 + g * 128 + c16 + 8) = p1; }
            {
                const int j = 16 * w + c;
                LAS float* U = s == 0 ? US : XF;
#pragma unroll
                for (int tt = 0; tt < 4; ++tt) {
                    f32x4 ga = {0.f, 0.f, 0.f, 0.f}, gx = {0.f, 0.f, 0.f, 0.f};
#pragma unroll
                    for (int ks = 0; ks < 4; ++ks) { const bf16x8 xf = *(const LAS bf16x8*)(XB + (16 * tt + c) * 272 + ks * 64 + g4 * 16);
                        ga = __builtin_amdgcn_mfma_f32_16x16x32_bf16(xf, waf[s][ks], ga, 0, 0, 0); gx = __builtin_amdgcn_mfma_f32_16x16x32_bf16(xf, wxf[s][ks], gx, 0, 0, 0); }
#pragma unroll
                    for (int r = 0; r < 4; ++r) { const int t = 16 * tt + 4 * g4 + r;
                        const float rg = sigmoidf_(ga[r] + bav[s]), ig = sigmoidf_(gx[r] + bxv[s]);
                        const float a = __builtin_amdgcn_exp2f(-8.f * 1.4426950408889634f * rg * spv[s]);
                        const float xv = XF[t * LRU_LD + j];
                        AS[t * LRU_LD + j] = a; U[t * LRU_LD + j] = __builtin_amdgcn_sqrtf(fmaxf(1.f - a * a, 0.f)) * (ig * xv); }
                }
            }
            __syncthreads();
            if (tid < 128) {
                LAS float* U = s == 0 ? US : XF;
                const size_t ci = ((size_t)((s * BATCH + b) * 32 + n)) * 512 + g * 128 + tid;
                float h = 0.f, ap = 1.f;
#pragma unroll 8
                for (int st = 0; st < 64; ++st) { const int t = s ? 63 - st : st; const float a = AS[t * LRU_LD + tid], u = U[t * LRU_LD + tid]; h = a * h + u; ap *= a;
                    PT[t * 128 + tid] = (unsigned short)f2bf(ap);
                    if (s == 0) US[t * LRU_LD + tid] = h; else US[t * LRU_LD + tid] += h; }
                CAR_A[ci] = ap; CAR_H[ci] = h;
            }
            __syncthreads();
        }
        {
            const int t = tid >> 3, c16 = (tid & 7) * 16;
            const size_t m = (size_t)b * SEQ + t0 + t;
            unsigned oo[8];
#pragma unroll
            for (int e = 0; e < 8; ++e) oo[e] = pk2(US[t * LRU_LD + c16 + 2 * e], US[t * LRU_LD + c16 + 2 * e + 1]);
            v4u o0, o1; o0.x = oo[0]; o0.y = oo[1]; o0.z = oo[2]; o0.w = oo[3]; o1.x = oo[4]; o1.y = oo[5]; o1.z = oo[6]; o1.w = oo[7];
            *(GAS v4u*)(LS + m * 512 + g * 128 + c16) = o0; *(GAS v4u*)(LS + m * 512 + g * 128 + c16 + 8) = o1;
            const v4u p0 = *(const LAS v4u*)(PT + t * 128 + c16), p1 = *(const LAS v4u*)(PT + t * 128 + c16 + 8);
            *(GAS v4u*)(LPB + m * 512 + g * 128 + c16) = p0; *(GAS v4u*)(LPB + m * 512 + g * 128 + c16 + 8) = p1;
        }
    }
}
__device__ __forceinline__ void lru_out_phase(const Frame& F, const bf16* __restrict__ PB, const bf16* __restrict__ LS, const bf16* __restrict__ LPF, const bf16* __restrict__ LPB, const float* __restrict__ CIN, bf16* __restrict__ MIX) {
    for (int task = F.bx * NTHREADS + F.tid; task < M * 64; task += F.G * NTHREADS) {
        const int m = task >> 6, c8 = (task & 63) * 8, b = m / SEQ, n = (m % SEQ) >> 6;
        const v4u sv = *(const GAS v4u*)(LS + (size_t)m * 512 + c8), pf = *(const GAS v4u*)(LPF + (size_t)m * 512 + c8), pb = *(const GAS v4u*)(LPB + (size_t)m * 512 + c8);
        const v4u yv = *(const GAS v4u*)(PB + (size_t)m * NPB + PB_CY + c8);
        const GAS f32x4* cfp = (const GAS f32x4*)(CIN + ((size_t)((0 * BATCH + b) * 32 + n)) * 512 + c8); const GAS f32x4* cbp = (const GAS f32x4*)(CIN + ((size_t)((1 * BATCH + b) * 32 + n)) * 512 + c8);
        const f32x4 cf0 = cfp[0], cf1 = cfp[1], cb0 = cbp[0], cb1 = cbp[1];
        const float cf[8] = {cf0.x, cf0.y, cf0.z, cf0.w, cf1.x, cf1.y, cf1.z, cf1.w}, cbv[8] = {cb0.x, cb0.y, cb0.z, cb0.w, cb1.x, cb1.y, cb1.z, cb1.w};
        const unsigned ss[4] = {sv.x, sv.y, sv.z, sv.w}, pp[4] = {pf.x, pf.y, pf.z, pf.w}, qq[4] = {pb.x, pb.y, pb.z, pb.w}, yy[4] = {yv.x, yv.y, yv.z, yv.w};
        unsigned oo[4];
#pragma unroll
        for (int e = 0; e < 4; ++e) {
            const float h0 = bf2f((unsigned short)(ss[e] & 0xffffu)) + bf2f((unsigned short)(pp[e] & 0xffffu)) * cf[2 * e] + bf2f((unsigned short)(qq[e] & 0xffffu)) * cbv[2 * e];
            const float h1 = bf2f((unsigned short)(ss[e] >> 16)) + bf2f((unsigned short)(pp[e] >> 16)) * cf[2 * e + 1] + bf2f((unsigned short)(qq[e] >> 16)) * cbv[2 * e + 1];
            oo[e] = pk2(h0 * gelu_tanh(bf2f((unsigned short)(yy[e] & 0xffffu))), h1 * gelu_tanh(bf2f((unsigned short)(yy[e] >> 16)))); }
        v4u o; o.x = oo[0]; o.y = oo[1]; o.z = oo[2]; o.w = oo[3];
        *(GAS v4u*)(MIX + (size_t)m * D + 1536 + c8) = o;
    }
}
__device__ __forceinline__ void lru_carry_phase(const Frame& F, const float* __restrict__ CAR_A, const float* __restrict__ CAR_H, float* __restrict__ CIN) {
    const int id = F.bx * NTHREADS + F.tid;
    if (id < 2 * BATCH * 512) {
        const int s = id >> 11, b = (id >> 9) & 3, ch = id & 511;
        const size_t base = ((size_t)((s * BATCH + b) * 32)) * 512 + ch;
        float av[32], hv[32];
#pragma unroll
        for (int n = 0; n < 32; ++n) { av[n] = CAR_A[base + (size_t)n * 512]; hv[n] = CAR_H[base + (size_t)n * 512]; }
        float h = 0.f;
        if (s == 0) {
#pragma unroll
            for (int n = 0; n < 32; ++n) { const float t = hv[n]; hv[n] = h; h = av[n] * h + t; }
        } else {
#pragma unroll
            for (int n = 31; n >= 0; --n) { const float t = hv[n]; hv[n] = h; h = av[n] * h + t; }
        }
#pragma unroll
        for (int n = 0; n < 32; ++n) CIN[base + (size_t)n * 512] = hv[n];
    }
}
#define WA_LOAD(colbase, u_) do { const int b_ = (u_) >> 7, hkv_ = (((u_) >> 4) & 7) >> 2, q0_ = ((u_) & 15) * 128; \
    _Pragma("unroll") for (int i_ = 0; i_ < 12; ++i_) { const int ch_ = tid + NTHREADS * i_, r_ = ch_ >> 4, col_ = ch_ & 15; int j_ = q0_ - 128 + r_; j_ = j_ < 0 ? 0 : (j_ > SEQ - 1 ? SEQ - 1 : j_); \
        kreg[i_] = *(const GAS v4u*)(PB + (size_t)(b_ * SEQ + j_) * NPB + (colbase) + hkv_ * 128 + col_ * 8); } } while (0)
#define WA_STORE(stride_) do { _Pragma("unroll") for (int i_ = 0; i_ < 12; ++i_) { const int ch_ = tid + NTHREADS * i_, r_ = ch_ >> 4, col_ = ch_ & 15; \
        *(LAS v4u*)(KS + r_ * (stride_) + col_ * 16) = kreg[i_]; } } while (0)
__device__ __forceinline__ void wattn_phase(const Frame& F, const bf16* __restrict__ PB, const float* __restrict__ rel_bias, const float* __restrict__ sink, bf16* __restrict__ MIX) {
    LAS unsigned char* KS = F.lds;
    LAS float* btab = (LAS float*)(F.lds + 384 * 288);
    const int lane = F.lane, g = lane >> 4, c = lane & 15, w = F.wave, tid = F.tid;
    constexpr int NUNITS = BATCH * 8 * (SEQ / 128);
    v4u kreg[12];
    int unit = F.bx, bias_hq = -1; float snk = 0.f;
    if (unit < NUNITS) WA_LOAD(O_AK, unit);
    while (unit < NUNITS) {
        const int b = unit >> 7, hq = (unit >> 4) & 7, qb = unit & 15;
        const int q0 = qb * 128;
        __syncthreads();
        WA_STORE(272);
        if (hq != bias_hq) { if (tid < 304) { const int rel = tid - 143; btab[tid] = (rel >= -128 && rel <= 128) ? rel_bias[t5_bucket(rel) * 8 + hq] : -1e30f; } snk = sink[hq]; bias_hq = hq; }
        __syncthreads();
        const bf16* qrow = PB + (size_t)(b * SEQ + q0 + 16 * w + c) * NPB + O_AQ + hq * 128 + g * 8;
        bf16x8 qfr[4];
#pragma unroll
        for (int ks = 0; ks < 4; ++ks) qfr[ks] = *(const GAS bf16x8*)(qrow + ks * 32);
        WA_LOAD(O_AV, unit);
        f32x4 S[17];
#pragma unroll
        for (int kt = 0; kt < 17; ++kt) S[kt] = (f32x4){0.f, 0.f, 0.f, 0.f};
#pragma unroll
        for (int ks = 0; ks < 4; ++ks) {
            const bf16x8 qf = qfr[ks];
#pragma unroll
            for (int kt = 0; kt < 17; ++kt) { const bf16x8 kf = *(const LAS bf16x8*)(KS + (16 * w + 16 * kt + c) * 272 + ks * 64 + g * 16); S[kt] = __builtin_amdgcn_mfma_f32_16x16x32_bf16(kf, qf, S[kt], 0, 0, 0);
                if (kt == 8 || kt == 16) __builtin_amdgcn_sched_barrier(0); }
        }
        float mx = snk;
        const int row_lo = (qb == 0) ? 128 : 0, row_n = ((qb == SEQ / 128 - 1) ? 256 : 384) - row_lo;
#pragma unroll
        for (int kt = 0; kt < 17; ++kt)
#pragma unroll
            for (int r = 0; r < 4; ++r) {
                const int row = 16 * w + 16 * kt + 4 * g + r;
                const float bias = btab[(4 * g - c + 15) + 16 * kt + r];
                const float s = ((unsigned)(row - row_lo) < (unsigned)row_n) ? S[kt][r] * 0.08838834764831845f + bias : -1e30f;
                S[kt][r] = s; mx = fmaxf(mx, s);
                if (r == 3 && (kt & 1)) __builtin_amdgcn_sched_barrier(0);
            }
        mx = fmaxf(mx, lane_xor_f(mx, 16, lane)); mx = fmaxf(mx, lane_xor_f(mx, 32, lane));
        float sum = 0.f;
#pragma unroll
        for (int kt = 0; kt < 17; ++kt)
#pragma unroll
            for (int r = 0; r < 4; ++r) { const float p = __builtin_amdgcn_exp2f((S[kt][r] - mx) * 1.4426950408889634f); S[kt][r] = p; sum += p; }
        sum += lane_xor_f(sum, 16, lane); sum += lane_xor_f(sum, 32, lane);
        sum += __builtin_amdgcn_exp2f((snk - mx) * 1.4426950408889634f);
        const float inv = 1.f / sum;
        bf16x8 pf[9];
#pragma unroll
        for (int s = 0; s < 9; ++s) { v4u t; t.x = pk2(S[2 * s][0] * inv, S[2 * s][1] * inv); t.y = pk2(S[2 * s][2] * inv, S[2 * s][3] * inv);
            if (s < 8) { t.z = pk2(S[2 * s + 1][0] * inv, S[2 * s + 1][1] * inv); t.w = pk2(S[2 * s + 1][2] * inv, S[2 * s + 1][3] * inv); } else { t.z = 0u; t.w = 0u; }
            pf[s] = __builtin_bit_cast(bf16x8, t); }
        __syncthreads();
        WA_STORE(288);
        __syncthreads();
        const int nxt = unit + F.G;
        if (nxt < NUNITS) WA_LOAD(O_AK, nxt);
        for (int dt = 0; dt < 8; ++dt) {
            f32x4 acc = {0.f, 0.f, 0.f, 0.f};
#pragma unroll
            for (int s = 0; s < 9; ++s) {
                LAS unsigned char* vp = KS + (16 * w + 32 * s + 4 * g + (c >> 2)) * 288 + (16 * dt + 4 * (c & 3)) * 2;
                const s16x4 lo = __builtin_amdgcn_ds_read_tr16_b64_v4i16((LAS s16x4*)vp);
                const s16x4 hi = __builtin_amdgcn_ds_read_tr16_b64_v4i16((LAS s16x4*)(vp + (s < 8 ? 16 * 288 : 0)));
                const bf16x8 vf = __builtin_shufflevector(lo, hi, 0, 1, 2, 3, 4, 5, 6, 7);
                acc = __builtin_amdgcn_mfma_f32_16x16x32_bf16(vf, pf[s], acc, 0, 0, 0);
            }
            v2u o; o.x = pk2(acc[0], acc[1]); o.y = pk2(acc[2], acc[3]);
            *(GAS v2u*)(MIX + (size_t)(b * SEQ + q0 + 16 * w + c) * D + hq * 128 + dt * 16 + 4 * g) = o;
        }
        unit = nxt;
    }
}
#undef WA_LOAD
#undef WA_STORE
#define XA_LOAD(u_, st_) do { const int b_ = (u_) >> 6, h_ = ((u_) >> 4) & 3; \
    if ((st_) < 4) { _Pragma("unroll") for (int i_ = 0; i_ < 8; ++i_) { const int row_ = (tid >> 4) + 32 * i_, col_ = tid & 15; \
            R[i_] = *(const GAS v4u*)(KX + (size_t)(b_ * MEM_LEN + row_) * D + h_ * 512 + (st_) * 128 + col_ * 8); } } \
    else { _Pragma("unroll") for (int i_ = 0; i_ < 8; ++i_) { const int row_ = (tid >> 5) + 16 * i_, col_ = tid & 31; \
            R[i_] = *(const GAS v4u*)(VT + (size_t)(h_ * 512 + ((st_) - 4) * 128 + row_) * MM + b_ * MEM_LEN + col_ * 8); } } } while (0)
#define XA_STORE(st_) do { if ((st_) < 4) { _Pragma("unroll") for (int i_ = 0; i_ < 8; ++i_) { const int row_ = (tid >> 4) + 32 * i_, col_ = tid & 15; *(LAS v4u*)(KS + row_ * 272 + col_ * 16) = R[i_]; } } \
    else { _Pragma("unroll") for (int i_ = 0; i_ < 8; ++i_) { const int row_ = (tid >> 5) + 16 * i_, col_ = tid & 31; *(LAS v4u*)(KS + row_ * 528 + col_ * 16) = R[i_]; } } } while (0)
__device__ __forceinline__ void xattn_phase(const Frame& F, const bf16* __restrict__ Q, const bf16* __restrict__ KX, const bf16* __restrict__ VT, bf16* __restrict__ O) {
    LAS unsigned char* KS = F.lds;
    const int lane = F.lane, g = lane >> 4, c = lane & 15, w = F.wave, tid = F.tid;
    constexpr int NUNITS = BATCH * 4 * (SEQ / 128);
    v4u R[8];
    int unit = F.bx;
    if (unit < NUNITS) XA_LOAD(unit, 0);
    while (unit < NUNITS) {
        const int b = unit >> 6, h = (unit >> 4) & 3, qb = unit & 15;
        const int m0 = b * SEQ + qb * 128 + w * 16;
        const int nxt = unit + F.G;
        f32x4 S[16];
#pragma unroll
        for (int kt = 0; kt < 16; ++kt) S[kt] = (f32x4){0.f, 0.f, 0.f, 0.f};
        const bf16* qrow = Q + (size_t)(m0 + c) * D + h * 512 + g * 8;
#pragma unroll
        for (int dc = 0; dc < 4; ++dc) {
            bf16x8 qf[4];
#pragma unroll
            for (int ks = 0; ks < 4; ++ks) qf[ks] = *(const GAS bf16x8*)(qrow + dc * 128 + ks * 32);
            __syncthreads();
            XA_STORE(dc);
            __syncthreads();
            XA_LOAD(unit, dc + 1);
#pragma unroll
            for (int ks = 0; ks < 4; ++ks) {
#pragma unroll
                for (int kt = 0; kt < 16; ++kt) { const bf16x8 kf = *(const LAS bf16x8*)(KS + (16 * kt + c) * 272 + ks * 64 + g * 16); S[kt] = __builtin_amdgcn_mfma_f32_16x16x32_bf16(kf, qf[ks], S[kt], 0, 0, 0); }
            }
        }
        float mx = -3.0e38f;
#pragma unroll
        for (int kt = 0; kt < 16; ++kt)
#pragma unroll
            for (int r = 0; r < 4; ++r) mx = fmaxf(mx, S[kt][r]);
        mx = fmaxf(mx, lane_xor_f(mx, 16, lane)); mx = fmaxf(mx, lane_xor_f(mx, 32, lane));
        const float sc2 = 0.044194173824159216f * 1.4426950408889634f;
        float sum = 0.f;
#pragma unroll
        for (int kt = 0; kt < 16; ++kt)
#pragma unroll
            for (int r = 0; r < 4; ++r) { const float p = __builtin_amdgcn_exp2f((S[kt][r] - mx) * sc2); S[kt][r] = p; sum += p; }
        sum += lane_xor_f(sum, 16, lane); sum += lane_xor_f(sum, 32, lane);
        const float inv = 1.f / sum;
        bf16x8 pf[8];
#pragma unroll
        for (int s = 0; s < 8; ++s) { v4u t; t.x = pk2(S[2 * s][0] * inv, S[2 * s][1] * inv); t.y = pk2(S[2 * s][2] * inv, S[2 * s][3] * inv); t.z = pk2(S[2 * s + 1][0] * inv, S[2 * s + 1][1] * inv); t.w = pk2(S[2 * s + 1][2] * inv, S[2 * s + 1][3] * inv);
            pf[s] = __builtin_bit_cast(bf16x8, t); }
#pragma unroll
        for (int dc = 0; dc < 4; ++dc) {
            __syncthreads();
            XA_STORE(4 + dc);
            __syncthreads();
            if (dc < 3) XA_LOAD(unit, 5 + dc); else if (nxt < NUNITS) XA_LOAD(nxt, 0);
            for (int dt = 0; dt < 8; ++dt) {
                f32x4 acc = {0.f, 0.f, 0.f, 0.f};
#pragma unroll
                for (int s = 0; s < 8; ++s) {
                    const LAS unsigned char* vp = KS + (16 * dt + c) * 528 + 64 * s + 8 * g;
                    const v2u lo = *(const LAS v2u*)vp, hi = *(const LAS v2u*)(vp + 32);
                    v4u t; t.x = lo.x; t.y = lo.y; t.z = hi.x; t.w = hi.y;
                    acc = __builtin_amdgcn_mfma_f32_16x16x32_bf16(__builtin_bit_cast(bf16x8, t), pf[s], acc, 0, 0, 0);
                }
                v2u o; o.x = pk2(acc[0], acc[1]); o.y = pk2(acc[2], acc[3]);
                *(GAS v2u*)(O + (size_t)(m0 + c) * D + h * 512 + dc * 128 + dt * 16 + 4 * g) = o;
            }
        }
        unit = nxt;
    }
}
#undef XA_LOAD
#undef XA_STORE
constexpr int NPL = 15;
enum Phase { PH_CONV = 0, PH_KV, PH_IN, PH_X1, PH_X2, PH_X3, PH_OUT, PH_RN1, PH_Q, PH_XA, PH_O, PH_RN2, PH_UP, PH_DOWN, PH_RN3 };
#define CAS __attribute__((address_space(4)))
struct Args { const float* in[31]; float* out; unsigned char* ws; int ph_lo, ph_hi, li, pad; };

__global__ void __launch_bounds__(NTHREADS, 2) fwd(Args args) {
    extern __shared__ __attribute__((aligned(16))) unsigned char lds[];
    Frame F;
    F.lds = (LAS unsigned char*)lds;
    const int wave_s = __builtin_amdgcn_readfirstlane(threadIdx.x >> 6);
    F.tid = threadIdx.x; F.lane = F.tid & 63; F.wave = wave_s;
    F.G = gridDim.x; F.bx = blockIdx.x;
    unsigned char* ws_top = args.ws;
    const int lo = args.ph_lo, hi = args.ph_hi;
    for (int u = F.tid; u < (LDS_BYTES - LDSCTL_OFF) / 4; u += NTHREADS) ((LAS unsigned*)(F.lds + LDSCTL_OFF))[u] = 0u;
    __syncthreads();
    XcdBarrier bar; bar.bar = (unsigned*)(ws_top + WS_CTL) + CW_BAR; bar.x = 0; bar.st = nullptr;
    const bool one_launch = (hi - lo) > 1;
    if (one_launch) bar = xcd_barrier_post((unsigned*)(ws_top + WS_CTL) + CW_BAR, (volatile LAS unsigned*)(F.lds + MISC_OFF) + 8);
#define SEAM(k) do { if (one_launch && (k) + 1 < hi) { xcd_barrier(bar); if (PROBE_REP & 512) xcd_barrier(bar); } } while (0)
#define IN(k) (lo <= (k) && (k) < hi)
#define REPS(bit) (1 + ((PROBE_REP >> (bit)) & 1))
#define PHASE_BEGIN() const CAS Args* ka_ = (const CAS Args*)__builtin_amdgcn_kernarg_segment_ptr(); asm volatile("" : "+s"(ka_)); \
    unsigned mk_ = ~0u; int l = l_it, bx_ = (int)blockIdx.x, G_ = (int)gridDim.x; asm volatile("" : "+s"(mk_), "+s"(l), "+s"(bx_), "+s"(G_)); F.bx = bx_; F.G = G_;     \
    int tz_ = (wave_s << 6) + (int)__builtin_amdgcn_mbcnt_hi(mk_, __builtin_amdgcn_mbcnt_lo(mk_, 0u)); asm volatile("" : "+v"(tz_)); F.tid = tz_; F.lane = tz_ & 63; F.wave = __builtin_amdgcn_readfirstlane(tz_ >> 6); \
    unsigned char* ws = ka_->ws; float* X = ka_->out; bf16* XN = (bf16*)(ws + WS_XN); bf16* Y = (bf16*)(ws + WS_Y); float* RS = (float*)(ws + WS_MISC + MISC_RS); unsigned char* wl = ws + WS_W + (size_t)(l % NWL) * WL_BYTES; \
    const int gw = F.bx * NWAVES + F.wave, NGW = F.G * NWAVES; (void)gw; (void)NGW; (void)X; (void)XN; (void)Y; (void)wl; (void)RS

    for (int l_it = 0; l_it < DEPTH; ++l_it) {
        const int pb = l_it * NPL;
        for (int rep_ = 0; rep_ < REPS(0); ++rep_) if (IN(pb + PH_CONV)) { PHASE_BEGIN();
            LAS float* scr = (LAS float*)(F.lds + RING_OFF + F.wave * 16384);
            const int lc0 = (NWL == 1) ? l : (l == 0 ? 0 : DEPTH), lc1 = (NWL == 1) ? l + 1 : DEPTH;
            for (int lc = lc0; lc < lc1; ++lc) {
                unsigned char* wb = ws + WS_W + (size_t)(lc % NWL) * WL_BYTES;
                const ConvSeg segs[10] = {
                    {ka_->in[3] + (size_t)lc * D * DIN, D, DIN, 0, 3072, (bf16*)(wb + WL_IN), 0, ka_->in[24] + (size_t)lc * D},
                    {ka_->in[3] + (size_t)lc * D * DIN, D, DIN, 3072, 32, (bf16*)(wb + WL_Z), 0, ka_->in[24] + (size_t)lc * D},
                    {ka_->in[3] + (size_t)lc * D * DIN, D, DIN, 3104, 1024, (bf16*)(wb + WL_IN), 3072, ka_->in[24] + (size_t)lc * D},
                    {ka_->in[4] + (size_t)lc * D * D, D, D, 0, D, (bf16*)(wb + WL_OUT), 0, nullptr},
                    {ka_->in[18] + (size_t)lc * D * D, D, D, 0, D, (bf16*)(wb + WL_XQ), 0, ka_->in[27] + (size_t)lc * D},
                    {ka_->in[19] + (size_t)lc * D * D, D, D, 0, D, (bf16*)(wb + WL_XK), 0, nullptr},
                    {ka_->in[20] + (size_t)lc * D * D, D, D, 0, D, (bf16*)(wb + WL_XV), 0, nullptr},
                    {ka_->in[21] + (size_t)lc * D * D, D, D, 0, D, (bf16*)(wb + WL_XO), 0, nullptr},
                    {ka_->in[22] + (size_t)lc * D * DFF, D, DFF, 0, DFF, (bf16*)(wb + WL_UP), 0, ka_->in[29] + (size_t)lc * D},
                    {ka_->in[23] + (size_t)lc * DFF * D, DFF, D, 0, D, (bf16*)(wb + WL_DOWN), 0, nullptr}};
                int total = 0;
#pragma unroll
                for (int s = 0; s < 10; ++s) total += seg_items(segs[s]);
                for (int it = gw; it < total; it += NGW) {
                    int r = it;
#pragma unroll
                    for (int s = 0; s < 10; ++s) { const int n = seg_items(segs[s]);
                        if (r >= 0 && r < n) p0_transpose_item(segs[s].W, segs[s].K, segs[s].N, segs[s].c0, segs[s].WT, segs[s].r0, segs[s].ncols / 32, segs[s].gain, scr, r, F.lane);
                        r -= n; }
                }
            }
            for (int lc = lc0; lc < lc1; ++lc) {
                bf16* lg = (bf16*)(ws + WS_W + (size_t)(lc % NWL) * WL_BYTES + WL_LRUG);
                for (int it = gw; it < 16 * 8; it += NGW) { const int mi = it >> 3, gate = mi >> 3, s = (mi >> 2) & 1, gg = mi & 3;
                    p0_transpose_item(ka_->in[gate ? 15 : 13] + ((size_t)lc * 8 + s * 4 + gg) * 16384, 128, 128, 0, lg + (size_t)((s * 2 + gate) * 4 + gg) * 16384, 0, 4, nullptr, scr, it & 7, F.lane); }
            }
            if (l == 0) for (int m = gw; m < M; m += NGW) init_row(F.lane, ka_->in[0] + (size_t)m * D, XN + (size_t)m * D, RS + m);
            for (int lc = lc0; lc < lc1; ++lc)
                for (int m = gw; m < MM; m += NGW) norm_row(F.lane, ka_->in[1] + (size_t)m * D, ka_->in[26] + (size_t)lc * D, (bf16*)(ws + WS_MEMN) + ((size_t)lc * MM + m) * D, nullptr);
        }
        if (l_it == 0 || NWL == 1) SEAM(pb + PH_CONV);
        for (int rep_ = 0; rep_ < REPS(1); ++rep_) if (IN(pb + PH_KV)) { PHASE_BEGIN();
            const int lc0 = (NWL == 1) ? l : (l == 0 ? 0 : DEPTH), lc1 = (NWL == 1) ? l + 1 : DEPTH;
            if (lc1 > lc0) {
                const bf16* base = (const bf16*)(ws + WS_W);
                pg8::Gemm g{base, base, 0, 0, D};
                pg8::KvOrder S; S.G = F.G; S.c = F.bx; S.NL = lc1 - lc0; S.l0 = lc0;
                S.memn_p0 = (int)((WS_MEMN - WS_W) / MiB) + 4 * lc0; S.memn_ps = 4;
                S.xk_p0 = (int)(((size_t)(lc0 % NWL) * WL_BYTES + WL_XK) / MiB); S.xv_p0 = (int)(((size_t)(lc0 % NWL) * WL_BYTES + WL_XV) / MiB); S.w_ps = (int)(WL_BYTES / MiB);
                pg8::EpiBf16<0> E{(bf16*)(ws + WS_KX), D, (bf16*)(ws + WS_VT), MM, nullptr};
                pg8::gemm_phase<pg8::EpiBf16<0>, pg8::KvOrder, true, true>(F.lds + RING_OFF, g, S, E, F.tid);
            }
        }
        if (l_it == 0 || NWL == 1) SEAM(pb + PH_KV);
        for (int rep_ = 0; rep_ < REPS(2); ++rep_) if (IN(pb + PH_IN)) { if (rep_ > 0 && (PROBE_REP & 1024)) xcd_barrier(bar); PHASE_BEGIN();
            pg8::Gemm g{XN, (const bf16*)(wl + WL_IN), M, NPB, D}; pg8::StaticOrder S; S.init(M, NPB, F.G, F.bx);
            pg8::EpiBf16<0> E{(bf16*)(ws + WS_PB), NPB, nullptr, 0, RS};
            pg8::gemm_phase<pg8::EpiBf16<0>, pg8::StaticOrder, true, true>(F.lds + RING_OFF, g, S, E, F.tid);
            for (int rz_ = 0; rz_ < 1 + ((PROBE_REP >> 12) & 1); ++rz_) zgemm(F, XN, (const bf16*)(wl + WL_Z), RS, (float*)(ws + WS_Z));
        }
        SEAM(pb + PH_IN);
        if (IN(pb + PH_X1)) { PHASE_BEGIN();
            for (int rep_ = 0; rep_ < REPS(3); ++rep_) gla_u_phase(F, (const bf16*)(ws + WS_PB), (const float*)(ws + WS_Z), ka_->in[6] + (size_t)l * 4096, ka_->in[7] + (size_t)l * 256, ka_->in[8] + (size_t)l * 4096, ka_->in[9] + (size_t)l * 256,
                        (float*)(ws + WS_GLAU), (float*)(ws + WS_MISC + MISC_DEC));
            for (int rep_ = 0; rep_ < REPS(5); ++rep_) lru_phase(F, (const bf16*)(ws + WS_PB), (const bf16*)(wl + WL_LRUG), ka_->in[11] + (size_t)l * 2048, ka_->in[12] + (size_t)l * 512, ka_->in[14] + (size_t)l * 1024, ka_->in[16] + (size_t)l * 1024, ka_->in[17] + (size_t)l * 1024,
                             (float*)(ws + WS_MISC + MISC_CAR_A), (float*)(ws + WS_MISC + MISC_CAR_H), (bf16*)(ws + WS_LRU), (bf16*)(ws + WS_LRU) + (size_t)M * 512, (bf16*)(ws + WS_LRU) + (size_t)2 * M * 512); }
        SEAM(pb + PH_X1);
        if (IN(pb + PH_X2)) { PHASE_BEGIN();
            gla_state_phase(F, (float*)(ws + WS_GLAU), (const float*)(ws + WS_MISC + MISC_DEC));
            lru_carry_phase(F, (const float*)(ws + WS_MISC + MISC_CAR_A), (const float*)(ws + WS_MISC + MISC_CAR_H), (float*)(ws + WS_MISC + MISC_CIN));
            for (int rep_ = 0; rep_ < REPS(6); ++rep_) wattn_phase(F, (const bf16*)(ws + WS_PB), ka_->in[2], ka_->in[5] + l * 8, (bf16*)(ws + WS_MIX)); }
        SEAM(pb + PH_X2);
        if (IN(pb + PH_X3)) { PHASE_BEGIN();
            for (int rep_ = 0; rep_ < REPS(7); ++rep_) gla_o_phase(F, (const bf16*)(ws + WS_PB), (const float*)(ws + WS_Z), ka_->in[6] + (size_t)l * 4096, ka_->in[7] + (size_t)l * 256, ka_->in[8] + (size_t)l * 4096, ka_->in[9] + (size_t)l * 256,
                        (const float*)(ws + WS_GLAU), ka_->in[10] + (size_t)l * 512, (bf16*)(ws + WS_MIX));
            for (int rep_ = 0; rep_ < REPS(8); ++rep_) lru_out_phase(F, (const bf16*)(ws + WS_PB), (const bf16*)(ws + WS_LRU), (const bf16*)(ws + WS_LRU) + (size_t)M * 512, (const bf16*)(ws + WS_LRU) + (size_t)2 * M * 512, (const float*)(ws + WS_MISC + MISC_CIN), (bf16*)(ws + WS_MIX)); }
        SEAM(pb + PH_X3);
        for (int rep_ = 0; rep_ < REPS(2); ++rep_) if (IN(pb + PH_OUT)) { if (rep_ > 0 && (PROBE_REP & 1024)) xcd_barrier(bar); PHASE_BEGIN();
            pg8::Gemm g{(const bf16*)(ws + WS_MIX), (const bf16*)(wl + WL_OUT), M, D, D}; pg8::StaticOrder S; S.init(M, D, F.G, F.bx);
            pg8::EpiBf16<0> E{Y, D, nullptr, 0, nullptr};
            pg8::gemm_phase<pg8::EpiBf16<0>, pg8::StaticOrder, true, true>(F.lds + RING_OFF, g, S, E, F.tid);
        }
        SEAM(pb + PH_OUT);
        if (IN(pb + PH_RN1)) { PHASE_BEGIN(); if (NGW * 4 == M) resid_rows<4>(F.lane, XN + (size_t)gw * D, Y + (size_t)gw * D, (size_t)NGW * D, ka_->in[25] + (size_t)l * D, RS + gw, (size_t)NGW, nullptr); else for (int m = gw; m < M; m += NGW) resid_row(F.lane, XN + (size_t)m * D, Y + (size_t)m * D, ka_->in[25] + (size_t)l * D, RS + m, nullptr);  if (PROBE_REP & 2048) resid_rows<4>(F.lane, XN + (size_t)gw * D, Y + (size_t)gw * D, (size_t)NGW * D, (const float*)(ws + WS_CTL + 512 * 1024), RS + gw, (size_t)NGW, nullptr); }
        SEAM(pb + PH_RN1);
        for (int rep_ = 0; rep_ < REPS(2); ++rep_) if (IN(pb + PH_Q)) { if (rep_ > 0 && (PROBE_REP & 1024)) xcd_barrier(bar); PHASE_BEGIN();
            pg8::Gemm g{XN, (const bf16*)(wl + WL_XQ), M, D, D}; pg8::StaticOrder S; S.init(M, D, F.G, F.bx);
            pg8::EpiBf16<0> E{(bf16*)(ws + WS_Q), D, nullptr, 0, RS};
            pg8::gemm_phase<pg8::EpiBf16<0>, pg8::StaticOrder, true, true>(F.lds + RING_OFF, g, S, E, F.tid);
        }
        SEAM(pb + PH_Q);
        for (int rep_ = 0; rep_ < REPS(4); ++rep_) if (IN(pb + PH_XA)) { PHASE_BEGIN(); xattn_phase(F, (const bf16*)(ws + WS_Q), (const bf16*)(ws + WS_KX) + (size_t)l * MM * D, (const bf16*)(ws + WS_VT) + (size_t)l * D * MM, (bf16*)(ws + WS_O)); }
        SEAM(pb + PH_XA);
        for (int rep_ = 0; rep_ < REPS(2); ++rep_) if (IN(pb + PH_O)) { if (rep_ > 0 && (PROBE_REP & 1024)) xcd_barrier(bar); PHASE_BEGIN();
            pg8::Gemm g{(const bf16*)(ws + WS_O), (const bf16*)(wl + WL_XO), M, D, D}; pg8::StaticOrder S; S.init(M, D, F.G, F.bx);
            pg8::EpiBf16<0> E{Y, D, nullptr, 0, nullptr};
            pg8::gemm_phase<pg8::EpiBf16<0>, pg8::StaticOrder, true, true>(F.lds + RING_OFF, g, S, E, F.tid);
        }
        SEAM(pb + PH_O);
        if (IN(pb + PH_RN2)) { PHASE_BEGIN(); if (NGW * 4 == M) resid_rows<4>(F.lane, XN + (size_t)gw * D, Y + (size_t)gw * D, (size_t)NGW * D, ka_->in[28] + (size_t)l * D, RS + gw, (size_t)NGW, nullptr); else for (int m = gw; m < M; m += NGW) resid_row(F.lane, XN + (size_t)m * D, Y + (size_t)m * D, ka_->in[28] + (size_t)l * D, RS + m, nullptr);  if (PROBE_REP & 2048) resid_rows<4>(F.lane, XN + (size_t)gw * D, Y + (size_t)gw * D, (size_t)NGW * D, (const float*)(ws + WS_CTL + 512 * 1024), RS + gw, (size_t)NGW, nullptr); }
        SEAM(pb + PH_RN2);
        for (int rep_ = 0; rep_ < REPS(2); ++rep_) if (IN(pb + PH_UP)) { if (rep_ > 0 && (PROBE_REP & 1024)) xcd_barrier(bar); PHASE_BEGIN();
            pg8::Gemm g{XN, (const bf16*)(wl + WL_UP), M, DFF, D}; pg8::StaticOrder S; S.init(M, DFF, F.G, F.bx);
            pg8::EpiBf16<1> E{(bf16*)(ws + WS_H), DFF, nullptr, 0, RS};
            pg8::gemm_phase<pg8::EpiBf16<1>, pg8::StaticOrder, true, true>(F.lds + RING_OFF, g, S, E, F.tid);
        }
        SEAM(pb + PH_UP);
        for (int rep_ = 0; rep_ < REPS(2); ++rep_) if (IN(pb + PH_DOWN)) { if (rep_ > 0 && (PROBE_REP & 1024)) xcd_barrier(bar); PHASE_BEGIN();
            pg8::Gemm g{(const bf16*)(ws + WS_H), (const bf16*)(wl + WL_DOWN), M, D, DFF}; pg8::StaticOrder S; S.init(M, D, F.G, F.bx);
            pg8::EpiBf16<0> E{Y, D, nullptr, 0, nullptr};
            pg8::gemm_phase<pg8::EpiBf16<0>, pg8::StaticOrder, true, true>(F.lds + RING_OFF, g, S, E, F.tid);
        }
        SEAM(pb + PH_DOWN);
        if (IN(pb + PH_RN3)) { PHASE_BEGIN(); if (NGW * 4 == M) resid_rows<4>(F.lane, XN + (size_t)gw * D, Y + (size_t)gw * D, (size_t)NGW * D, ka_->in[30] + (size_t)l * D, RS + gw, (size_t)NGW, (l + 1 < DEPTH) ? nullptr : X + (size_t)gw * D); else for (int m = gw; m < M; m += NGW) resid_row(F.lane, XN + (size_t)m * D, Y + (size_t)m * D, ka_->in[30] + (size_t)l * D, RS + m, (l + 1 < DEPTH) ? nullptr : X + (size_t)m * D);  if (PROBE_REP & 2048) resid_rows<4>(F.lane, XN + (size_t)gw * D, Y + (size_t)gw * D, (size_t)NGW * D, (const float*)(ws + WS_CTL + 512 * 1024), RS + gw, (size_t)NGW, nullptr); }
        SEAM(pb + PH_RN3);
    }
#undef IN
#undef SEAM
}
extern "C" void kernel_launch(void* const* d_in, const int* in_sizes, int n_in, void* d_out, int out_size, void* d_ws, size_t ws_size, hipStream_t stream) {
    static int grid = 0;
    if (grid == 0) {
        int dev = 0, cus = 0;
        if (n_in != 31 || out_size != M * D || ws_size < WS_END) { fprintf(stderr, "kernel_launch: built for 31 inputs, %d outputs, >= %zu bytes of workspace; got %d, %d, %zu\n", M * D, (size_t)WS_END, n_in, out_size, ws_size); grid = -1; return; }
        if (hipGetDevice(&dev) != hipSuccess || hipDeviceGetAttribute(&cus, hipDeviceAttributeMultiprocessorCount, dev) != hipSuccess) { fprintf(stderr, "kernel_launch: device query failed\n"); grid = -1; return; }
        if (hipFuncSetAttribute((const void*)fwd, hipFuncAttributeMaxDynamicSharedMemorySize, LDS_BYTES) != hipSuccess) { fprintf(stderr, "kernel_launch: hipFuncSetAttribute failed\n"); grid = -1; return; }
        int per_cu = 0;
        if (hipOccupancyMaxActiveBlocksPerMultiprocessor(&per_cu, (const void*)fwd, NTHREADS, LDS_BYTES) != hipSuccess || per_cu < 1) { fprintf(stderr, "kernel_launch: occupancy query reports %d workgroups per CU\n", per_cu); (void)hipGetLastError(); }
        grid = cus;
    }
    if (grid < 0) return;
    unsigned char* ws = (unsigned char*)d_ws;
    (void)hipMemsetAsync(ws + WS_CTL, 0, CTL_ZERO_BYTES, stream);
    Args a{};
    for (int i = 0; i < 31; ++i) a.in[i] = (const float*)d_in[i];
    a.out = (float*)d_out; a.ws = ws;
#if defined(MK_PER_PHASE) && MK_PER_PHASE
    for (int p = 0; p < DEPTH * NPL; ++p) { if (NWL == 4 && p >= NPL && (p % NPL) < 2) continue; a.ph_lo = p; a.ph_hi = p + 1; hipLaunchKernelGGL(fwd, dim3(grid), dim3(NTHREADS), LDS_BYTES, stream, a); }
#else
    a.ph_lo = 0; a.ph_hi = DEPTH * NPL;
    hipLaunchKernelGGL(fwd, dim3(grid), dim3(NTHREADS), LDS_BYTES, stream, a);
    const hipError_t le = hipPeekAtLastError();
    if (le != hipSuccess) fprintf(stderr, "kernel_launch: launch failed: %s\n", hipGetErrorName(le));
#endif
}
```

Measured before the change: 4.313 ms.

## Double-buffer weight conversion, batch init rows, and use LDS-only barriers

The weight conversion phase becomes one flat loop over all layers and segments, driven by a constant segment table, and is software-pipelined so the global loads for the next item are issued before the current item is transposed and stored. The init pass loads four rows per wave together when the work divides evenly. Many __syncthreads calls in the GLA, LRU and attention paths become a barrier that waits only on LDS counters, so outstanding global loads are not drained at each barrier. This raises register use, and the weaker barrier relies on no cross-thread dependence through global memory at those points.

Result: no change. 4.342 ms (median of 2 runs) (+0.7%).

```diff
diff --git a/kernel.hip b/kernel.hip
--- a/kernel.hip
+++ b/kernel.hip
@@ -242,6 +242,7 @@
 constexpr int LDS_BYTES = 147456;
 
 #define GAS __attribute__((address_space(1)))
+#define CAS __attribute__((address_space(4)))
 #define LAS __attribute__((address_space(3)))
 typedef unsigned short bf16;
 typedef unsigned v4u __attribute__((ext_vector_type(4)));
@@ -250,6 +251,7 @@
 typedef short bf16x8 __attribute__((ext_vector_type(8)));
 typedef short s16x4 __attribute__((ext_vector_type(4)));
 #define LDS_WAIT() asm volatile("s_waitcnt lgkmcnt(0)" ::: "memory")
+#define LBAR() do { asm volatile("s_waitcnt lgkmcnt(0)" ::: "memory"); __builtin_amdgcn_s_barrier(); asm volatile("" ::: "memory"); } while (0)
 #define VM_WAIT() asm volatile("s_waitcnt vmcnt(0)" ::: "memory")
 __device__ __forceinline__ unsigned f2bf(float f) { unsigned u = __builtin_bit_cast(unsigned, f); return (u + 0x7fffu + ((u >> 16) & 1u)) >> 16; }
 __device__ __forceinline__ unsigned pk2(float lo, float hi) { return f2bf(lo) | (f2bf(hi) << 16); }
@@ -298,6 +300,15 @@
 }
 struct ConvSeg { const float* W; int K, N, c0, ncols; bf16* WT; int r0; const float* gain; };
 __device__ __forceinline__ int seg_items(const ConvSeg& s) { return (s.K / 64) * (s.ncols / 32); }
+struct SegC { int in_idx, K, N, c0, ncols, r0, gain_idx; unsigned wl_off; unsigned lstride; };
+__device__ const SegC SEGC[10] = {
+    {3, D, DIN, 0, 3072, 0, 24, (unsigned)WL_IN, (unsigned)(D * DIN)}, {3, D, DIN, 3072, 32, 0, 24, (unsigned)WL_Z, (unsigned)(D * DIN)}, {3, D, DIN, 3104, 1024, 3072, 24, (unsigned)WL_IN, (unsigned)(D * DIN)},
+    {4, D, D, 0, D, 0, -1, (unsigned)WL_OUT, (unsigned)(D * D)}, {18, D, D, 0, D, 0, 27, (unsigned)WL_XQ, (unsigned)(D * D)}, {19, D, D, 0, D, 0, -1, (unsigned)WL_XK, (unsigned)(D * D)},
+    {20, D, D, 0, D, 0, -1, (unsigned)WL_XV, (unsigned)(D * D)}, {21, D, D, 0, D, 0, -1, (unsigned)WL_XO, (unsigned)(D * D)}, {22, D, DFF, 0, DFF, 0, 29, (unsigned)WL_UP, (unsigned)(D * DFF)},
+    {23, DFF, D, 0, D, 0, -1, (unsigned)WL_DOWN, (unsigned)(DFF * D)}};
+__device__ const int SEG_START[11] = {0, 3072, 3104, 4128, 6176, 8224, 10272, 12320, 14368, 22560, 30752};
+constexpr int CONV_ITEMS_PER_LAYER = 30752;
+struct ConvDesc { const float* src; const float* gk; bf16* dst; int N, K; };
 
 __device__ __forceinline__ void norm_row(int lane, const float* src, const float* g, bf16* xn, float* copy_dst) {
     const GAS f32x4* xr = (const GAS f32x4*)src + lane; const GAS f32x4* gr = (const GAS f32x4*)g + lane;
@@ -309,6 +320,22 @@
 #pragma unroll
     for (int j = 0; j < 8; ++j) { const f32x4 gg = gr[64 * j]; v2u w; w.x = pk2(v[j].x * r * gg.x, v[j].y * r * gg.y); w.y = pk2(v[j].z * r * gg.z, v[j].w * r * gg.w); o8[64 * j] = w;
         if (copy_dst) ((GAS f32x4*)copy_dst + lane)[64 * j] = v[j]; }
+}
+template <int NR>
+__device__ __forceinline__ void init_rows(int lane, const float* x0, bf16* xb0, float* rs0, size_t row_stride) {
+    f32x4 a[NR][4], b[NR][4];
+#pragma unroll
+    for (int i = 0; i < NR; ++i)
+#pragma unroll
+        for (int j = 0; j < 4; ++j) { const int ch = lane + 64 * j; const GAS f32x4* xr = (const GAS f32x4*)(x0 + i * row_stride * D); a[i][j] = xr[2 * ch]; b[i][j] = xr[2 * ch + 1]; }
+#pragma unroll
+    for (int i = 0; i < NR; ++i) { float s = 0.f; GAS v4u* ob = (GAS v4u*)(xb0 + i * row_stride * D);
+#pragma unroll
+        for (int j = 0; j < 4; ++j) { const int ch = lane + 64 * j; const f32x4 p = a[i][j], q = b[i][j];
+            s += (p.x * p.x + p.y * p.y) + (p.z * p.z + p.w * p.w) + (q.x * q.x + q.y * q.y) + (q.z * q.z + q.w * q.w);
+            v4u w; w.x = pk2(p.x, p.y); w.y = pk2(p.z, p.w); w.z = pk2(q.x, q.y); w.w = pk2(q.z, q.w); ob[ch] = w; }
+        s = wave_sum(s, lane);
+        if (lane == 0) rs0[i * row_stride] = rsqrtf(s * (1.f / D) + EPS); }
 }
 __device__ __forceinline__ void init_row(int lane, const float* x, bf16* xb, float* rs) {
     const GAS f32x4* xr = (const GAS f32x4*)x; GAS v4u* ob = (GAS v4u*)xb;
@@ -393,9 +420,9 @@
 #pragma unroll 8
         for (int ks = 0; ks < 16; ++ks) { const bf16x8 a = *(const GAS bf16x8*)(ap + ks * 32), x = *(const GAS bf16x8*)(b0 + ks * 32), y = *(const GAS bf16x8*)(b1p + ks * 32);
             acc0 = __builtin_amdgcn_mfma_f32_16x16x32_bf16(a, x, acc0, 0, 0, 0); acc1 = __builtin_amdgcn_mfma_f32_16x16x32_bf16(a, y, acc1, 0, 0, 0); }
-        __syncthreads();
+        LBAR();
         red[(w * 2 + 0) * 64 + lane] = acc0; red[(w * 2 + 1) * 64 + lane] = acc1;
-        __syncthreads();
+        LBAR();
         if (kq == 0) {
 #pragma unroll
             for (int ct = 0; ct < 2; ++ct) { f32x4 s = red[(w * 2 + ct) * 64 + lane];
@@ -475,6 +502,42 @@
     }
     __syncthreads();
 }
+__device__ __forceinline__ void conv_weights_phase(const Frame& F, const float* const CAS* inp, unsigned char* ws, int lc0, int lc1, LAS float* scr, int gw, int NGW) {
+    {
+                const int nflat = (lc1 - lc0) * CONV_ITEMS_PER_LAYER;
+#define CONV_DESC(f_, d_) do { const int lc_ = lc0 + (f_) / CONV_ITEMS_PER_LAYER, r_ = (f_) % CONV_ITEMS_PER_LAYER; int s_ = 0; \
+        _Pragma("unroll") for (int q_ = 1; q_ < 10; ++q_) s_ += (r_ >= SEG_START[q_]) ? 1 : 0; \
+        const SegC sc_ = SEGC[s_]; const int it_ = r_ - SEG_START[s_], nblk_ = sc_.ncols / 32, kb_ = it_ / nblk_, nb_ = it_ % nblk_, k0_ = 64 * kb_, n0_ = 32 * nb_, c_ = F.lane & 7; \
+        (d_).N = sc_.N; (d_).K = sc_.K; \
+        (d_).src = inp[sc_.in_idx] + (size_t)lc_ * sc_.lstride + (size_t)(k0_ + (F.lane >> 3)) * sc_.N + sc_.c0 + n0_ + 4 * c_; \
+        (d_).gk = sc_.gain_idx >= 0 ? inp[sc_.gain_idx] + (size_t)lc_ * D + k0_ + 8 * c_ : nullptr; \
+        (d_).dst = (bf16*)(ws + WS_W + (size_t)(lc_ % NWL) * WL_BYTES + sc_.wl_off) + (size_t)(sc_.r0 + n0_ + (F.lane >> 3)) * sc_.K + k0_ + 8 * c_; } while (0)
+#define CONV_LOAD(d_, wv_, g0_, g1_) do { _Pragma("unroll") for (int i_ = 0; i_ < 8; ++i_) wv_[i_] = *(const GAS f32x4*)((d_).src + (size_t)(8 * i_) * (d_).N); \
+        g0_ = (f32x4){1.f, 1.f, 1.f, 1.f}; g1_ = g0_; if ((d_).gk) { g0_ = *(const GAS f32x4*)(d_).gk; g1_ = *(const GAS f32x4*)((d_).gk + 4); } } while (0)
+#define CONV_STORE(d_, wv_, g0_, g1_) do { _Pragma("unroll") for (int i_ = 0; i_ < 8; ++i_) { LAS float* p_ = scr + (8 * i_ + (F.lane >> 3)) * 33 + 4 * (F.lane & 7); p_[0] = wv_[i_].x; p_[1] = wv_[i_].y; p_[2] = wv_[i_].z; p_[3] = wv_[i_].w; } \
+        LDS_WAIT(); asm volatile("" ::: "memory"); \
+        _Pragma("unroll") for (int j_ = 0; j_ < 4; ++j_) { const LAS float* s_ = scr + (8 * (F.lane & 7)) * 33 + (F.lane >> 3) + 8 * j_; \
+            v4u o_; o_.x = pk2(s_[0 * 33] * g0_.x, s_[1 * 33] * g0_.y); o_.y = pk2(s_[2 * 33] * g0_.z, s_[3 * 33] * g0_.w); o_.z = pk2(s_[4 * 33] * g1_.x, s_[5 * 33] * g1_.y); o_.w = pk2(s_[6 * 33] * g1_.z, s_[7 * 33] * g1_.w); \
+            *(GAS v4u*)((d_).dst + (size_t)(8 * j_) * (d_).K) = o_; } \
+        LDS_WAIT(); asm volatile("" ::: "memory"); } while (0)
+                ConvDesc dA, dB; f32x4 wA[8], wB[8], gA0, gA1, gB0, gB1;
+                int f = gw;
+                if (f < nflat) { CONV_DESC(f, dA); CONV_LOAD(dA, wA, gA0, gA1); }
+                while (f < nflat) {
+                    const int f1 = f + NGW;
+                    if (f1 < nflat) { CONV_DESC(f1, dB); CONV_LOAD(dB, wB, gB0, gB1); }
+                    CONV_STORE(dA, wA, gA0, gA1);
+                    if (f1 >= nflat) break;
+                    const int f2 = f1 + NGW;
+                    if (f2 < nflat) { CONV_DESC(f2, dA); CONV_LOAD(dA, wA, gA0, gA1); }
+                    CONV_STORE(dB, wB, gB0, gB1);
+                    f = f2;
+                }
+#undef CONV_DESC
+#undef CONV_LOAD
+#undef CONV_STORE
+            }
+}
 constexpr size_t MISC_DEC = 3 * MiB;
 constexpr int GL_Z = 0, GL_TF = 8192, GL_TB = 10240, GL_VI = 12288, GL_A = 30720, GL_B = 39936, GL_P = 49152, GL_SI = 58368, GL_OF = 76800, GL_VS = 288;
 __device__ __forceinline__ bf16x8 tr_frag(LAS unsigned char* p, int stride4) {
@@ -492,7 +555,7 @@
     LAS float* ZS = (LAS float*)(F.lds + GL_Z); LAS float* TF = (LAS float*)(F.lds + GL_TF); LAS float* TB = (LAS float*)(F.lds + GL_TB);
     const int tid = F.tid, k = tid & 63, tg = F.wave;
     ((LAS f32x4*)ZS)[tid] = zreg;
-    __syncthreads();
+    LBAR();
 #pragma unroll
     for (int i = 0; i < 8; ++i) { const int t = tg * 8 + i; float af = W.bfv, ab = W.bbv;
 #pragma unroll
@@ -503,7 +566,7 @@
 #pragma unroll
     for (int i = 6; i >= 0; --i) cb[i] += cb[i + 1];
     TF[tg * 64 + k] = cf[7]; TB[tg * 64 + k] = cb[0];
-    __syncthreads();
+    LBAR();
     float ef = 0.f, eb = 0.f; totf = 0.f; totb = 0.f;
 #pragma unroll
     for (int g2 = 0; g2 < 8; ++g2) { const float a = TF[g2 * 64 + k], bq = TB[g2 * 64 + k]; totf += a; totb += bq; ef += (g2 < tg) ? a : 0.f; eb += (g2 > tg) ? bq : 0.f; }
@@ -533,7 +596,7 @@
 #pragma unroll
         for (int i = 0; i < 8; ++i) kraw[i] = PB[(m0 + tg * 8 + i) * NPB + O_BK + h * 64 + k];
         v4u vr[2]; gla_load_v(F, PB, m0, h, vr);
-        __syncthreads();
+        LBAR();
         float cf[8], cb[8], totf, totb;
         gla_gates(F, zreg, W, cf, cb, totf, totb);
 #pragma unroll
@@ -543,7 +606,7 @@
         const size_t ub = (size_t)(b * 4 + h) * 32 + n;
         if (tg == 0) { DEC[ub * 64 + k] = __expf(totf); DEC[(ub + 512) * 64 + k] = __expf(totb); }
         gla_store_v(F, vr);
-        __syncthreads();
+        LBAR();
         bf16x8 vf[2];
 #pragma unroll
         for (int ts = 0; ts < 2; ++ts) vf[ts] = tr_frag(VI + (32 * ts + 8 * g + (c >> 2)) * GL_VS + (16 * w + 4 * (c & 3)) * 2, 4 * GL_VS);
@@ -605,7 +668,7 @@
 #pragma unroll
             for (int q4 = 0; q4 < 4; ++q4) sreg[d][q4] = sp[q4]; }
         const v4u g0 = *(const GAS v4u*)(PB + (m0 + (tid >> 3)) * NPB + O_BG + h * 128 + (tid & 7) * 16), g1 = *(const GAS v4u*)(PB + (m0 + (tid >> 3)) * NPB + O_BG + h * 128 + (tid & 7) * 16 + 8);
-        __syncthreads();
+        LBAR();
         float cf[8], cb[8], totf, totb;
         gla_gates(F, zreg, W, cf, cb, totf, totb);
         float qv[8], kv[8];
@@ -617,7 +680,7 @@
         for (int tt = 0; tt < 4; ++tt) acc[tt] = (f32x4){0.f, 0.f, 0.f, 0.f};
 #pragma unroll
         for (int d = 0; d < 2; ++d) {
-            __syncthreads();
+            LBAR();
 #pragma unroll
             for (int i = 0; i < 8; ++i) { const int t = tg * 8 + i; const float cc = d ? cb[i] : cf[i];
                 *(LAS unsigned short*)(QI + t * 144 + k * 2) = (unsigned short)f2bf(qv[i] * __expf(cc));
@@ -626,7 +689,7 @@
                 const f32x4 s0 = sreg[d][0], s1 = sreg[d][1], s2 = sreg[d][2], s3 = sreg[d][3];
                 v4u o0, o1; o0.x = pk2(s0.x, s0.y); o0.y = pk2(s0.z, s0.w); o0.z = pk2(s1.x, s1.y); o0.w = pk2(s1.z, s1.w); o1.x = pk2(s2.x, s2.y); o1.y = pk2(s2.z, s2.w); o1.z = pk2(s3.x, s3.y); o1.w = pk2(s3.z, s3.w);
                 *(LAS v4u*)(SI + row * GL_VS + c16 * 2) = o0; *(LAS v4u*)(SI + row * GL_VS + c16 * 2 + 16) = o1; }
-            __syncthreads();
+            LBAR();
 #pragma unroll
             for (int q2 = 0; q2 < 2; ++q2) {
                 const int id = 2 * w + q2, tt = id >> 2, jt = id & 3;
@@ -638,7 +701,7 @@
                 for (int r = 0; r < 4; ++r) { const int t = 16 * tt + 4 * g + r, j = 16 * jt + c; const bool keep = d ? (j > t) : (j <= t);
                     *(LAS unsigned short*)(PI + t * 144 + j * 2) = (unsigned short)f2bf(keep ? p[r] : 0.f); }
             }
-            __syncthreads();
+            LBAR();
             bf16x8 vf[2], sf[2];
 #pragma unroll
             for (int s2 = 0; s2 < 2; ++s2) { vf[s2] = tr_frag(VI + (32 * s2 + 8 * g + (c >> 2)) * GL_VS + (16 * w + 4 * (c & 3)) * 2, 4 * GL_VS);
@@ -654,7 +717,7 @@
         for (int tt = 0; tt < 4; ++tt)
 #pragma unroll
             for (int r = 0; r < 4; ++r) OF[(16 * tt + 4 * g + r) * 132 + 16 * w + c] = acc[tt][r];
-        __syncthreads();
+        LBAR();
         {   const int t = tid >> 3, c16 = (tid & 7) * 16;
             float o[16]; float ss = 0.f;
 #pragma unroll
@@ -703,7 +766,7 @@
             cb0 = cb[ch]; cb1 = cb[ch + 1];
             g_loaded = g;
         }
-        __syncthreads();
+        LBAR();
         {
             const int ch2 = tid & 63, tb = (tid >> 6) * 8, ch = g * 128 + 2 * ch2;
             const float b0 = cb0, b1 = cb1;
@@ -718,7 +781,7 @@
                 XF[(tb + r) * LRU_LD + 2 * ch2] = y0; XF[(tb + r) * LRU_LD + 2 * ch2 + 1] = y1;
                 *(LAS unsigned*)(XB + (tb + r) * 272 + ch2 * 4) = pk2(y0, y1); }
         }
-        __syncthreads();
+        LBAR();
 #pragma unroll
         for (int s = 0; s < 2; ++s) {
             if (s == 1) {
@@ -742,7 +805,7 @@
                         AS[t * LRU_LD + j] = a; U[t * LRU_LD + j] = __builtin_amdgcn_sqrtf(fmaxf(1.f - a * a, 0.f)) * (ig * xv); }
                 }
             }
-            __syncthreads();
+            LBAR();
             if (tid < 128) {
                 LAS float* U = s == 0 ? US : XF;
                 const size_t ci = ((size_t)((s * BATCH + b) * 32 + n)) * 512 + g * 128 + tid;
@@ -753,7 +816,7 @@
                     if (s == 0) US[t * LRU_LD + tid] = h; else US[t * LRU_LD + tid] += h; }
                 CAR_A[ci] = ap; CAR_H[ci] = h;
             }
-            __syncthreads();
+            LBAR();
         }
         {
             const int t = tid >> 3, c16 = (tid & 7) * 16;
@@ -823,10 +886,10 @@
     while (unit < NUNITS) {
         const int b = unit >> 7, hq = (unit >> 4) & 7, qb = unit & 15;
         const int q0 = qb * 128;
-        __syncthreads();
+        LBAR();
         WA_STORE(272);
         if (hq != bias_hq) { if (tid < 304) { const int rel = tid - 143; btab[tid] = (rel >= -128 && rel <= 128) ? rel_bias[t5_bucket(rel) * 8 + hq] : -1e30f; } snk = sink[hq]; bias_hq = hq; }
-        __syncthreads();
+        LBAR();
         const bf16* qrow = PB + (size_t)(b * SEQ + q0 + 16 * w + c) * NPB + O_AQ + hq * 128 + g * 8;
         bf16x8 qfr[4];
 #pragma unroll
@@ -868,9 +931,9 @@
         for (int s = 0; s < 9; ++s) { v4u t; t.x = pk2(S[2 * s][0] * inv, S[2 * s][1] * inv); t.y = pk2(S[2 * s][2] * inv, S[2 * s][3] * inv);
             if (s < 8) { t.z = pk2(S[2 * s + 1][0] * inv, S[2 * s + 1][1] * inv); t.w = pk2(S[2 * s + 1][2] * inv, S[2 * s + 1][3] * inv); } else { t.z = 0u; t.w = 0u; }
             pf[s] = __builtin_bit_cast(bf16x8, t); }
-        __syncthreads();
+        LBAR();
         WA_STORE(288);
-        __syncthreads();
+        LBAR();
         const int nxt = unit + F.G;
         if (nxt < NUNITS) WA_LOAD(O_AK, nxt);
         for (int dt = 0; dt < 8; ++dt) {
@@ -918,9 +981,9 @@
             bf16x8 qf[4];
 #pragma unroll
             for (int ks = 0; ks < 4; ++ks) qf[ks] = *(const GAS bf16x8*)(qrow + dc * 128 + ks * 32);
-            __syncthreads();
+            LBAR();
             XA_STORE(dc);
-            __syncthreads();
+            LBAR();
             XA_LOAD(unit, dc + 1);
 #pragma unroll
             for (int ks = 0; ks < 4; ++ks) {
@@ -948,9 +1011,9 @@
             pf[s] = __builtin_bit_cast(bf16x8, t); }
 #pragma unroll
         for (int dc = 0; dc < 4; ++dc) {
-            __syncthreads();
+            LBAR();
             XA_STORE(4 + dc);
-            __syncthreads();
+            LBAR();
             if (dc < 3) XA_LOAD(unit, 5 + dc); else if (nxt < NUNITS) XA_LOAD(nxt, 0);
             for (int dt = 0; dt < 8; ++dt) {
                 f32x4 acc = {0.f, 0.f, 0.f, 0.f};
@@ -972,7 +1035,6 @@
 #undef XA_STORE
 constexpr int NPL = 15;
 enum Phase { PH_CONV = 0, PH_KV, PH_IN, PH_X1, PH_X2, PH_X3, PH_OUT, PH_RN1, PH_Q, PH_XA, PH_O, PH_RN2, PH_UP, PH_DOWN, PH_RN3 };
-#define CAS __attribute__((address_space(4)))
 struct Args { const float* in[31]; float* out; unsigned char* ws; int ph_lo, ph_hi, li, pad; };
 
 __global__ void __launch_bounds__(NTHREADS, 2) fwd(Args args) {
@@ -1003,36 +1065,13 @@
         for (int rep_ = 0; rep_ < REPS(0); ++rep_) if (IN(pb + PH_CONV)) { PHASE_BEGIN();
             LAS float* scr = (LAS float*)(F.lds + RING_OFF + F.wave * 16384);
             const int lc0 = (NWL == 1) ? l : (l == 0 ? 0 : DEPTH), lc1 = (NWL == 1) ? l + 1 : DEPTH;
-            for (int lc = lc0; lc < lc1; ++lc) {
-                unsigned char* wb = ws + WS_W + (size_t)(lc % NWL) * WL_BYTES;
-                const ConvSeg segs[10] = {
-                    {ka_->in[3] + (size_t)lc * D * DIN, D, DIN, 0, 3072, (bf16*)(wb + WL_IN), 0, ka_->in[24] + (size_t)lc * D},
-                    {ka_->in[3] + (size_t)lc * D * DIN, D, DIN, 3072, 32, (bf16*)(wb + WL_Z), 0, ka_->in[24] + (size_t)lc * D},
-                    {ka_->in[3] + (size_t)lc * D * DIN, D, DIN, 3104, 1024, (bf16*)(wb + WL_IN), 3072, ka_->in[24] + (size_t)lc * D},
-                    {ka_->in[4] + (size_t)lc * D * D, D, D, 0, D, (bf16*)(wb + WL_OUT), 0, nullptr},
-                    {ka_->in[18] + (size_t)lc * D * D, D, D, 0, D, (bf16*)(wb + WL_XQ), 0, ka_->in[27] + (size_t)lc * D},
-                    {ka_->in[19] + (size_t)lc * D * D, D, D, 0, D, (bf16*)(wb + WL_XK), 0, nullptr},
-                    {ka_->in[20] + (size_t)lc * D * D, D, D, 0, D, (bf16*)(wb + WL_XV), 0, nullptr},
-                    {ka_->in[21] + (size_t)lc * D * D, D, D, 0, D, (bf16*)(wb + WL_XO), 0, nullptr},
-                    {ka_->in[22] + (size_t)lc * D * DFF, D, DFF, 0, DFF, (bf16*)(wb + WL_UP), 0, ka_->in[29] + (size_t)lc * D},
-                    {ka_->in[23] + (size_t)lc * DFF * D, DFF, D, 0, D, (bf16*)(wb + WL_DOWN), 0, nullptr}};
-                int total = 0;
-#pragma unroll
-                for (int s = 0; s < 10; ++s) total += seg_items(segs[s]);
-                for (int it = gw; it < total; it += NGW) {
-                    int r = it;
-#pragma unroll
-                    for (int s = 0; s < 10; ++s) { const int n = seg_items(segs[s]);
-                        if (r >= 0 && r < n) p0_transpose_item(segs[s].W, segs[s].K, segs[s].N, segs[s].c0, segs[s].WT, segs[s].r0, segs[s].ncols / 32, segs[s].gain, scr, r, F.lane);
-                        r -= n; }
-                }
-            }
+            conv_weights_phase(F, ka_->in, ws, lc0, lc1, scr, gw, NGW);
             for (int lc = lc0; lc < lc1; ++lc) {
                 bf16* lg = (bf16*)(ws + WS_W + (size_t)(lc % NWL) * WL_BYTES + WL_LRUG);
                 for (int it = gw; it < 16 * 8; it += NGW) { const int mi = it >> 3, gate = mi >> 3, s = (mi >> 2) & 1, gg = mi & 3;
                     p0_transpose_item(ka_->in[gate ? 15 : 13] + ((size_t)lc * 8 + s * 4 + gg) * 16384, 128, 128, 0, lg + (size_t)((s * 2 + gate) * 4 + gg) * 16384, 0, 4, nullptr, scr, it & 7, F.lane); }
             }
-            if (l == 0) for (int m = gw; m < M; m += NGW) init_row(F.lane, ka_->in[0] + (size_t)m * D, XN + (size_t)m * D, RS + m);
+            if (l == 0) { if (NGW * 4 == M) init_rows<4>(F.lane, ka_->in[0] + (size_t)gw * D, XN + (size_t)gw * D, RS + gw, (size_t)NGW); else for (int m = gw; m < M; m += NGW) init_row(F.lane, ka_->in[0] + (size_t)m * D, XN + (size_t)m * D, RS + m); }
             for (int lc = lc0; lc < lc1; ++lc)
                 for (int m = gw; m < MM; m += NGW) norm_row(F.lane, ka_->in[1] + (size_t)m * D, ka_->in[26] + (size_t)lc * D, (bf16*)(ws + WS_MEMN) + ((size_t)lc * MM + m) * D, nullptr);
         }
```
